# Kernel optimization log

Measured on AMD Instinct MI355X. Metric: run time of the kernel, lower is better.

## Reference

```python
"""Hybrid bidirectional encoder trunk (2 layers), applied to two request groups with shared weights.

Per layer:
  h = RMSNorm(x)
  z = h @ W_in  (one combined projection; columns split into Fourier | conv GLU value | conv GLU gate | q | k | v | branch gates)
  branch A: real part of orthonormal 2-D DFT over (positions, 128 channels) for each of 4 channel groups, then linear map to D_MODEL
  branch B: Conformer conv module: GLU -> centred depthwise conv (width 31) -> LayerNorm -> swish -> pointwise map to D_MODEL
  branch C: 2-D neighbourhood attention on a (ROWS x 64) token grid, window min(8,ROWS) x 16 clamped at borders,
            QK-RMSNorm, learned per-head 2-D relative-offset bias, then linear map to D_MODEL
  merged = sum_b sigmoid(gate_b(h)) * branch_b ; x = x + merged @ W_out
  x = x + relu(RMSNorm(x) @ W1)^2 @ W2
Inputs: x_prompt (BATCH, SEQ, D_MODEL), x_sample (DEC_BATCH, DEC_SEQ, D_MODEL), weights stacked over DEPTH.
Outputs: (y_prompt (BATCH, SEQ, D_MODEL), y_sample (DEC_BATCH, DEC_SEQ, D_MODEL)).
"""
import math
import jax, jax.numpy as jnp
from jax import lax
import numpy as np

D_MODEL = 2048
BATCH = 16
SEQ = 2048
DEPTH = 2
DEC_BATCH = 2
DEC_SEQ = 8192

GRID_W = 64
F_GROUPS = 4
F_GROUP_DIM = 128
F_W = F_GROUPS * F_GROUP_DIM
C_W = 512
CONV_K = 31
CONV_PAD = CONV_K // 2
N_HEADS = 8
HEAD_DIM = 128
A_W = N_HEADS * HEAD_DIM
WIN_R = 8
WIN_C = 16
KEY_COLS = 2 * WIN_C
N_COL_BLOCKS = GRID_W // WIN_C
N_BRANCH = 3
OFF_F = 0
OFF_CA = OFF_F + F_W
OFF_CG = OFF_CA + C_W
OFF_Q = OFF_CG + C_W
OFF_K = OFF_Q + A_W
OFF_V = OFF_K + A_W
OFF_G = OFF_V + A_W
IN_COLS = OFF_G + N_BRANCH * D_MODEL
D_FF = 4 * D_MODEL
EPS = 1e-6
NEG_INF = -1e30


def rms_norm(x, g):
    xf = x.astype(jnp.float32)
    y = xf * lax.rsqrt(jnp.mean(xf * xf, axis=-1, keepdims=True) + EPS)
    return (y * g.astype(jnp.float32)).astype(x.dtype)


def layer_norm(x, g, b):
    xf = x.astype(jnp.float32)
    mu = jnp.mean(xf, axis=-1, keepdims=True)
    xc = xf - mu
    y = xc * lax.rsqrt(jnp.mean(xc * xc, axis=-1, keepdims=True) + EPS)
    return (y * g.astype(jnp.float32) + b.astype(jnp.float32)).astype(x.dtype)


def fourier_mix(u):
    b, s, _ = u.shape
    uf = u.astype(jnp.float32).reshape(b, s, F_GROUPS, F_GROUP_DIM)
    y = jnp.fft.fft2(uf, axes=(1, 3), norm='ortho').real
    return y.reshape(b, s, F_W).astype(u.dtype)


def conv_module(a, g, dw, db, ln_g, ln_b):
    u = a * jax.nn.sigmoid(g)
    y = lax.conv_general_dilated(
        u, dw[:, None, :].astype(u.dtype), window_strides=(1,),
        padding=[(CONV_PAD, CONV_PAD)],
        dimension_numbers=('NWC', 'WIO', 'NWC'),
        feature_group_count=C_W) + db
    return jax.nn.silu(layer_norm(y, ln_g, ln_b))


def na_column_tables():
    col_starts = tuple(min(max(j * WIN_C - WIN_C // 2, 0), GRID_W - KEY_COLS)
                       for j in range(N_COL_BLOCKS))
    j = np.arange(N_COL_BLOCKS)[:, None, None]
    qi = np.arange(WIN_C)[None, :, None]
    kk = np.arange(KEY_COLS)[None, None, :]
    c = j * WIN_C + qi
    start = np.clip(c - WIN_C // 2, 0, GRID_W - WIN_C)
    kc = np.asarray(col_starts)[:, None, None] + kk
    mask = (kc >= start) & (kc < start + WIN_C)
    dc = np.clip(kc - c, -(WIN_C - 1), WIN_C - 1) + (WIN_C - 1)
    return col_starts, mask[:, :, None, :], dc[:, :, None, :].astype(np.int32)


def neighbourhood_attention(q, k, v, rpb):
    b, s = q.shape[0], q.shape[1]
    rows = s // GRID_W
    kr = min(WIN_R, rows)
    scale = 1.0 / math.sqrt(HEAD_DIM)
    qg = q.reshape(b, rows, GRID_W, N_HEADS, HEAD_DIM)
    kg = k.reshape(b, rows, GRID_W, N_HEADS, HEAD_DIM)
    vg = v.reshape(b, rows, GRID_W, N_HEADS, HEAD_DIM)
    col_starts, mask, dc_idx = na_column_tables()

    def row_step(r):
        rs = jnp.clip(r - kr // 2, 0, rows - kr)
        k_rows = lax.dynamic_slice_in_dim(kg, rs, kr, axis=1)
        v_rows = lax.dynamic_slice_in_dim(vg, rs, kr, axis=1)
        kb = jnp.stack([k_rows[:, :, c0:c0 + KEY_COLS] for c0 in col_starts], axis=1)
        vb = jnp.stack([v_rows[:, :, c0:c0 + KEY_COLS] for c0 in col_starts], axis=1)
        qr = lax.dynamic_index_in_dim(qg, r, axis=1, keepdims=False)
        qr = qr.reshape(b, N_COL_BLOCKS, WIN_C, N_HEADS, HEAD_DIM)
        sc = jnp.einsum('bjqhd,bjrkhd->bhjqrk', qr, kb).astype(jnp.float32) * scale
        dr_idx = rs + jnp.arange(kr) - r + (WIN_R - 1)
        bias = rpb[:, dr_idx[None, None, :, None], dc_idx]
        sc = jnp.where(mask, sc + bias.astype(jnp.float32)[None], NEG_INF)
        p = jax.nn.softmax(sc, axis=(-2, -1))
        o = jnp.einsum('bhjqrk,bjrkhd->bjqhd', p.astype(vb.dtype), vb)
        return o.reshape(b, GRID_W, A_W)

    out = lax.map(row_step, jnp.arange(rows))
    return out.transpose(1, 0, 2, 3).reshape(b, s, A_W)


def encoder_layer(x, n1, w_in, b_g, w_f, dw, db, ln_g, ln_b, w_c, qg_, kg_, rpb, w_a, w_o, n2, w1, w2):
    b, s, _ = x.shape
    h = rms_norm(x, n1)
    z = jnp.einsum('bsd,dn->bsn', h, w_in)
    y_f = jnp.einsum('bsc,cd->bsd', fourier_mix(z[..., OFF_F:OFF_CA]), w_f)
    u_c = conv_module(z[..., OFF_CA:OFF_CG], z[..., OFF_CG:OFF_Q], dw, db, ln_g, ln_b)
    y_c = jnp.einsum('bsc,cd->bsd', u_c, w_c)
    q = rms_norm(z[..., OFF_Q:OFF_K].reshape(b, s, N_HEADS, HEAD_DIM), qg_)
    k = rms_norm(z[..., OFF_K:OFF_V].reshape(b, s, N_HEADS, HEAD_DIM), kg_)
    v = z[..., OFF_V:OFF_G].reshape(b, s, N_HEADS, HEAD_DIM)
    y_a = jnp.einsum('bsc,cd->bsd', neighbourhood_attention(q, k, v, rpb), w_a)
    gates = jax.nn.sigmoid(z[..., OFF_G:] + b_g).reshape(b, s, N_BRANCH, D_MODEL)
    merged = gates[:, :, 0] * y_f + gates[:, :, 1] * y_c + gates[:, :, 2] * y_a
    x = x + jnp.einsum('bsd,de->bse', merged, w_o)
    h2 = rms_norm(x, n2)
    a = jax.nn.relu(jnp.einsum('bsd,df->bsf', h2, w1))
    return x + jnp.einsum('bsf,fd->bsd', a * a, w2)


def setup_inputs(seed: int = 0) -> dict:
    key = jax.random.key(seed)
    ks = jax.random.split(key, 20)
    f32 = jnp.float32
    nrm = lambda k, shape, sc: jax.random.normal(k, shape, f32) * sc
    return {
        'x_prompt': nrm(ks[0], (BATCH, SEQ, D_MODEL), 1.0),
        'x_sample': nrm(ks[1], (DEC_BATCH, DEC_SEQ, D_MODEL), 1.0),
        'norm1_g': 1.0 + nrm(ks[2], (DEPTH, D_MODEL), 0.02),
        'w_in': nrm(ks[3], (DEPTH, D_MODEL, IN_COLS), D_MODEL ** -0.5),
        'b_gate': nrm(ks[4], (DEPTH, N_BRANCH * D_MODEL), 0.1),
        'w_fourier': nrm(ks[5], (DEPTH, F_W, D_MODEL), F_W ** -0.5),
        'conv_dw': nrm(ks[6], (DEPTH, CONV_K, C_W), CONV_K ** -0.5),
        'conv_db': nrm(ks[7], (DEPTH, C_W), 0.02),
        'conv_ln_g': 1.0 + nrm(ks[8], (DEPTH, C_W), 0.02),
        'conv_ln_b': nrm(ks[9], (DEPTH, C_W), 0.02),
        'w_conv_out': nrm(ks[10], (DEPTH, C_W, D_MODEL), C_W ** -0.5),
        'q_norm_g': 1.0 + nrm(ks[11], (DEPTH, HEAD_DIM), 0.02),
        'k_norm_g': 1.0 + nrm(ks[12], (DEPTH, HEAD_DIM), 0.02),
        'rpb': nrm(ks[13], (DEPTH, N_HEADS, 2 * WIN_R - 1, 2 * WIN_C - 1), 0.1),
        'w_attn_out': nrm(ks[14], (DEPTH, A_W, D_MODEL), A_W ** -0.5),
        'w_out': nrm(ks[15], (DEPTH, D_MODEL, D_MODEL), D_MODEL ** -0.5),
        'norm2_g': 1.0 + nrm(ks[16], (DEPTH, D_MODEL), 0.02),
        'w_mlp_in': nrm(ks[17], (DEPTH, D_MODEL, D_FF), D_MODEL ** -0.5),
        'w_mlp_out': nrm(ks[18], (DEPTH, D_FF, D_MODEL), D_FF ** -0.5),
    }


def reference(x_prompt, x_sample, norm1_g, w_in, b_gate, w_fourier, conv_dw, conv_db, conv_ln_g, conv_ln_b,
              w_conv_out, q_norm_g, k_norm_g, rpb, w_attn_out, w_out, norm2_g, w_mlp_in, w_mlp_out):
    def trunk(x):
        for l in range(DEPTH):
            x = encoder_layer(x, norm1_g[l], w_in[l], b_gate[l], w_fourier[l], conv_dw[l], conv_db[l],
                              conv_ln_g[l], conv_ln_b[l], w_conv_out[l], q_norm_g[l], k_norm_g[l], rpb[l],
                              w_attn_out[l], w_out[l], norm2_g[l], w_mlp_in[l], w_mlp_out[l])
        return x
    y_prompt = trunk(x_prompt)
    y_sample = trunk(x_sample)
    return (y_prompt, y_sample)
```

## Files before the change

kernel.hip:

```cpp
#include <hip/hip_runtime.h>
#include <hip/hip_cooperative_groups.h>
#include <cstdio>
namespace cg = cooperative_groups;

#ifndef MODE_MULTI
#define MODE_MULTI 1
#endif

#define LAS __attribute__((address_space(3)))
typedef unsigned short bf16_t;
typedef short bf16x8 __attribute__((ext_vector_type(8)));
typedef float f32x4 __attribute__((ext_vector_type(4)));
typedef unsigned u32x4 __attribute__((ext_vector_type(4)));
typedef unsigned u32x2 __attribute__((ext_vector_type(2)));

constexpr int DM = 2048, CH = 16384, NCHUNK = 3, DFF = 8192;
constexpr int ZW = 9216;
constexpr int ZQ = 1024, ZK = 2048, ZG = 3072;
constexpr int XW = 2560;
constexpr float EPS = 1e-6f;
constexpr int NTHREADS = 512, NBLOCKS = 256, NWAVES_TOTAL = 2048;
constexpr int LDS_BYTES = 131072;

constexpr size_t SZ_WIN = (size_t)10752 * 2048 * 2, SZ_W1 = (size_t)8192 * 2048 * 2, SZ_W2 = SZ_W1, SZ_WO = (size_t)2048 * 2048 * 2, SZ_WCAT = (size_t)2048 * XW * 2;
constexpr size_t SZ_LAYER = SZ_WIN + SZ_W1 + SZ_W2 + SZ_WO + SZ_WCAT;
constexpr size_t OFF_W = 0;
constexpr size_t OFF_FM = OFF_W + 2 * SZ_LAYER;
constexpr size_t OFF_H = OFF_FM + (size_t)4096 * 2048 * 2;
constexpr size_t OFF_Z = OFF_H + (size_t)CH * 2048 * 2;
constexpr size_t OFF_TT = OFF_Z + (size_t)CH * ZW * 2;
constexpr size_t OFF_E = OFF_TT + (size_t)1536 * CH * 2;
constexpr size_t OFF_X = OFF_E + (size_t)CH * 1024 * 2;
constexpr size_t OFF_M = OFF_X + (size_t)CH * XW * 2;
constexpr size_t WS_END = OFF_M + (size_t)CH * 2048 * 2;

struct Params { const float* in[19]; float* out; unsigned char* ws; int ph_lo, ph_hi; };

__device__ __forceinline__ int opaque_tid() { int t = threadIdx.x; asm volatile("" : "+v"(t)); return t; }
__device__ __forceinline__ unsigned cvt_pk_bf16(float lo, float hi) { unsigned r; asm("v_cvt_pk_bf16_f32 %0, %1, %2" : "=v"(r) : "v"(lo), "v"(hi)); return r; }
__device__ __forceinline__ float bf_lo(unsigned w) { return __uint_as_float(w << 16); }
__device__ __forceinline__ float bf_hi(unsigned w) { return __uint_as_float(w & 0xffff0000u); }
__device__ __forceinline__ float bf2f(bf16_t b) { return __uint_as_float(((unsigned)b) << 16); }
__device__ __forceinline__ float sigmoidf_(float x) { return __builtin_amdgcn_rcpf(1.0f + __expf(-x)); }
__device__ __forceinline__ u32x4 pack8(const f32x4 a, const f32x4 b) { u32x4 w; w.x = cvt_pk_bf16(a[0], a[1]); w.y = cvt_pk_bf16(a[2], a[3]); w.z = cvt_pk_bf16(b[0], b[1]); w.w = cvt_pk_bf16(b[2], b[3]); return w; }
__device__ __forceinline__ void unpack8(const u32x4 w, f32x4& a, f32x4& b) { a[0] = bf_lo(w.x); a[1] = bf_hi(w.x); a[2] = bf_lo(w.y); a[3] = bf_hi(w.y); b[0] = bf_lo(w.z); b[1] = bf_hi(w.z); b[2] = bf_lo(w.w); b[3] = bf_hi(w.w); }

namespace pg8 {
constexpr int BM = 256, BK = 64, HALF = 128, HTB = HALF * BK * 2, STAGE_BYTES = 8 * HTB, NXCD = 8, WGM = 8;
__device__ __forceinline__ int lds_byte(int r, int c) { const int st = (r >> 4) * 2 + (c >> 5), rr = r & 15, cc = c & 31, ob = rr * 64 + cc * 2; return st * 1024 + (ob ^ (((ob >> 9) & 1) << 5)); }
__device__ __forceinline__ void stage_rc(int b, int& R, int& C) { const int st = b / 1024, sb = b % 1024, swz = sb ^ (((sb >> 9) & 1) << 5); R = (st >> 1) * 16 + swz / 64; C = (st & 1) * 32 + (swz % 64) / 2; }
__device__ __forceinline__ int perm32(int rho) { const int n = rho >> 4, i = rho & 15; return 8 * (i >> 2) + 4 * n + (i & 3); }

struct Unit { int pm, pn, aux, nt; const char* A; const char* B; };

__device__ __forceinline__ void remap(int L, int nM, int nN, int& pm, int& pn) {
    const int nwg = nM * nN; int wgid = L;
    { const int q = nwg / NXCD, r = nwg % NXCD, xcd = wgid % NXCD, off = wgid / NXCD; wgid = (xcd < r ? xcd * (q + 1) : r * (q + 1) + (xcd - r) * q) + off; }
    const int nig = WGM * nN, gid = wgid / nig, fm = gid * WGM, gsz = (nM - fm) < WGM ? (nM - fm) : WGM;
    pm = fm + ((wgid % nig) % gsz); pn = (wgid % nig) / gsz;
}

template <class Epi, class Sched>
__device__ __forceinline__ void gemm_phase(LAS unsigned char* lds, const int lda, const int ldb, const Sched& S, const Epi& E) {
    const int tid = opaque_tid(), wid = __builtin_amdgcn_readfirstlane(tid >> 6), lane = tid & 63, wr = wid >> 2, wc = wid & 3, fr = lane & 15, fq = lane >> 4;
    unsigned voffA[2], voffB[2];
#pragma unroll
    for (int i = 0; i < 2; ++i) { int R, C; stage_rc(tid * 16 + i * 8192, R, C); const int Rb = Epi::PERM ? ((R & ~31) + perm32(R & 31)) : R;
        voffA[i] = (unsigned)(R * lda + C) * 2u; voffB[i] = (unsigned)(Rb * ldb + C) * 2u; }
    const size_t kstep = (size_t)(BK * 2);
    const size_t hstepA = (size_t)HALF * lda * 2, hstepB = (size_t)HALF * ldb * 2;
    const unsigned ldsw = (unsigned)wid * 1024u;
    const int aoff = lds_byte(wr * 64 + fr, fq * 8), boff = lds_byte(wc * 32 + fr, fq * 8);
#define PG8_SA(b, h) (((b) * 2 + (h)) * HTB)
#define PG8_SB(b, h) ((4 + (b) * 2 + (h)) * HTB)
#define PG8_STAGE(bufoff, gbase, voff) do { _Pragma("unroll") for (int _i = 0; _i < 2; ++_i) \
        __builtin_amdgcn_global_load_lds((const unsigned*)((const char*)(gbase) + (voff)[_i]), (LAS unsigned*)(lds + (bufoff) + ldsw + _i * 8192), 16, 0, 0); } while (0)
#define PG8_LDA(dst, b, h) do { _Pragma("unroll") for (int m = 0; m < 4; ++m) _Pragma("unroll") for (int k = 0; k < 2; ++k) dst[m][k] = *(const LAS bf16x8*)(lds + PG8_SA(b, h) + aoff + m * 2048 + k * 1024); } while (0)
#define PG8_LDB(dst, b, h) do { _Pragma("unroll") for (int n = 0; n < 2; ++n) _Pragma("unroll") for (int k = 0; k < 2; ++k) dst[n][k] = *(const LAS bf16x8*)(lds + PG8_SB(b, h) + boff + n * 2048 + k * 1024); } while (0)
#define PG8_MMA(ai, bj, At, Bt) do { __builtin_amdgcn_s_setprio(1); _Pragma("unroll") for (int m = 0; m < 4; ++m) _Pragma("unroll") for (int n = 0; n < 2; ++n) _Pragma("unroll") for (int k = 0; k < 2; ++k) \
        acc[ai][bj][m][n] = __builtin_amdgcn_mfma_f32_16x16x32_bf16(Bt[n][k], At[m][k], acc[ai][bj][m][n], 0, 0, 0); __builtin_amdgcn_s_setprio(0); } while (0)
#define PG8_WAIT_V(n) asm volatile("s_waitcnt vmcnt(" #n ")" ::: "memory")
#define PG8_WAIT_L(n) asm volatile("s_waitcnt lgkmcnt(" #n ")" ::: "memory")
#define PG8_BAR __builtin_amdgcn_s_barrier()
#define PG8_SCHED __builtin_amdgcn_sched_barrier(0)
    Unit cur, nxt; int ui = 0;
    if (!S.next(0, cur)) return;
    f32x4 acc[2][2][4][2];
#pragma unroll
    for (int a = 0; a < 2; ++a)
#pragma unroll
        for (int b = 0; b < 2; ++b)
#pragma unroll
            for (int m = 0; m < 4; ++m)
#pragma unroll
                for (int n = 0; n < 2; ++n) acc[a][b][m][n] = (f32x4){0.f, 0.f, 0.f, 0.f};
    bf16x8 At[4][2], B0[2][2], B1[2][2];
    const char* cA = cur.A; const char* cB = cur.B;
    PG8_STAGE(PG8_SB(0, 0), cB, voffB); PG8_STAGE(PG8_SA(0, 0), cA, voffA); PG8_STAGE(PG8_SB(0, 1), cB + hstepB, voffB); PG8_STAGE(PG8_SA(0, 1), cA + hstepA, voffA);
    if (wr == 1) PG8_BAR;
    PG8_WAIT_V(4); PG8_BAR;
    PG8_STAGE(PG8_SB(1, 0), cB + kstep, voffB); PG8_STAGE(PG8_SA(1, 0), cA + kstep, voffA); PG8_STAGE(PG8_SB(1, 1), cB + hstepB + kstep, voffB);
    PG8_WAIT_V(6); PG8_BAR;
    for (;;) {
        const bool has_next = S.next(ui + 1, nxt);
        const char* nA = has_next ? nxt.A : cA; const char* nB = has_next ? nxt.B : cB;
        const int nt = cur.nt;
        for (int t = 0; t < nt; t += 2) {
            const bool last = (t == nt - 2);
            const char* a1 = cA + (size_t)(t + 1) * kstep;
            const char* a2 = last ? nA : cA + (size_t)(t + 2) * kstep; const char* b2 = last ? nB : cB + (size_t)(t + 2) * kstep;
            const char* a3 = a2 + kstep; const char* b3 = b2 + kstep;
            PG8_LDB(B0, 0, 0); PG8_SCHED; PG8_LDA(At, 0, 0); PG8_STAGE(PG8_SA(1, 1), a1 + hstepA, voffA);
            PG8_WAIT_L(8); PG8_BAR; PG8_WAIT_L(0); PG8_MMA(0, 0, At, B0); PG8_BAR; PG8_SCHED;
            PG8_LDB(B1, 0, 1); PG8_STAGE(PG8_SB(0, 0), b2, voffB);
            PG8_BAR; PG8_WAIT_L(0); PG8_MMA(0, 1, At, B1); PG8_BAR;
            PG8_LDA(At, 0, 1); PG8_STAGE(PG8_SA(0, 0), a2, voffA);
            PG8_BAR; PG8_WAIT_L(0); PG8_MMA(1, 0, At, B0); PG8_BAR; PG8_SCHED;
            PG8_STAGE(PG8_SB(0, 1), b2 + hstepB, voffB);
            PG8_WAIT_V(6); PG8_BAR; PG8_MMA(1, 1, At, B1); PG8_BAR;
            PG8_LDB(B0, 1, 0); PG8_SCHED; PG8_LDA(At, 1, 0); PG8_STAGE(PG8_SA(0, 1), a2 + hstepA, voffA);
            PG8_WAIT_L(8); PG8_BAR; PG8_WAIT_L(0); PG8_MMA(0, 0, At, B0); PG8_BAR; PG8_SCHED;
            PG8_LDB(B1, 1, 1); PG8_STAGE(PG8_SB(1, 0), b3, voffB);
            PG8_BAR; PG8_WAIT_L(0); PG8_MMA(0, 1, At, B1); PG8_BAR;
            PG8_LDA(At, 1, 1); PG8_STAGE(PG8_SA(1, 0), a3, voffA);
            PG8_BAR; PG8_WAIT_L(0); PG8_MMA(1, 0, At, B0); PG8_BAR; PG8_SCHED;
            PG8_STAGE(PG8_SB(1, 1), b3 + hstepB, voffB);
            PG8_WAIT_V(6); PG8_BAR; PG8_MMA(1, 1, At, B1); PG8_BAR;
        }
        E(acc, cur, wr, wc, fr, fq);
        if (!has_next) break;
#pragma unroll
        for (int a = 0; a < 2; ++a)
#pragma unroll
            for (int b = 0; b < 2; ++b)
#pragma unroll
                for (int m = 0; m < 4; ++m)
#pragma unroll
                    for (int n = 0; n < 2; ++n) acc[a][b][m][n] = (f32x4){0.f, 0.f, 0.f, 0.f};
        cur = nxt; cA = nA; cB = nB; ++ui;
    }
    PG8_WAIT_V(0);
    if (wr == 0) PG8_BAR;
    PG8_BAR;
#undef PG8_SA
#undef PG8_SB
#undef PG8_STAGE
#undef PG8_LDA
#undef PG8_LDB
#undef PG8_MMA
#undef PG8_WAIT_V
#undef PG8_WAIT_L
#undef PG8_BAR
#undef PG8_SCHED
}
}
using pg8::Unit;
typedef f32x4 AccT[2][2][4][2];

struct SchedB {
    const char* H; const char* W; int G, c;
    __device__ __forceinline__ bool next(int i, Unit& u) const {
        const int L = i * G + c; if (L >= 2688) return false; u.nt = 32;
        if (L < 2304) { pg8::remap(L, 64, 36, u.pm, u.pn); u.aux = 0; u.A = H + (size_t)u.pm * 256 * 2048 * 2; u.B = W + (size_t)(1536 + u.pn * 256) * 2048 * 2; }
        else { pg8::remap(L - 2304, 6, 64, u.pm, u.pn); u.aux = 1; u.A = W + (size_t)u.pm * 256 * 2048 * 2; u.B = H + (size_t)u.pn * 256 * 2048 * 2; }
        return true; }
};
struct SchedDFT {
    const char* Fm; const char* TT; int G, c;
    __device__ __forceinline__ bool next(int i, Unit& u) const {
        const int L = i * G + c; if (L >= 256) return false; int pmv, pn; pg8::remap(L, 128, 2, pmv, pn);
        const int pb = pmv >> 4; u.pm = pmv & 15; u.pn = pn; u.aux = pb; u.nt = 32;
        u.A = Fm + (size_t)u.pm * 256 * 2048 * 2; u.B = TT + ((size_t)pn * 256 * CH + (size_t)pb * 2048) * 2; return true; }
};
struct SchedMrg {
    const char* X; const char* W; int G, c;
    __device__ __forceinline__ bool next(int i, Unit& u) const {
        const int ti = i / 3, seg = i - ti * 3; const int L = ti * G + c; if (L >= 512) return false; pg8::remap(L, 64, 8, u.pm, u.pn);
        const int koff = seg == 0 ? 0 : (seg == 1 ? 1024 : 1536); u.nt = seg == 1 ? 8 : 16; u.aux = seg;
        u.A = X + ((size_t)u.pm * 256 * XW + koff) * 2; u.B = W + ((size_t)u.pn * 256 * XW + koff) * 2; return true; }
};
struct SchedPlain { const char* A; const char* B; int nM, nN, lda, ldb, nt, G, c;
    __device__ __forceinline__ bool next(int i, Unit& u) const {
        const int L = i * G + c; if (L >= nM * nN) return false; pg8::remap(L, nM, nN, u.pm, u.pn); u.aux = 0; u.nt = nt;
        u.A = A + (size_t)u.pm * 256 * lda * 2; u.B = B + (size_t)u.pn * 256 * ldb * 2; return true; }
};

struct EpiB { static constexpr bool PERM = true; bf16_t* Z; bf16_t* TT; const float* bg; int sample;
    __device__ __forceinline__ void operator()(const AccT& acc, const Unit& u, int wr, int wc, int fr, int fq) const {
        const int row0 = u.pm * 256 + wr * 64 + fr, col0 = u.pn * 256 + wc * 32 + 8 * fq;
        if (u.aux == 0) {
            const bool gate = u.pn >= 12;
#pragma unroll
            for (int bj = 0; bj < 2; ++bj) {
                f32x4 b0 = {0.f, 0.f, 0.f, 0.f}, b1 = b0;
                if (gate) { b0 = *(const f32x4*)(bg + col0 + bj * 128 - ZG); b1 = *(const f32x4*)(bg + col0 + bj * 128 - ZG + 4); }
#pragma unroll
                for (int ai = 0; ai < 2; ++ai)
#pragma unroll
                    for (int m = 0; m < 4; ++m) {
                        f32x4 v0 = acc[ai][bj][m][0], v1 = acc[ai][bj][m][1];
                        if (gate) {
#pragma unroll
                            for (int j = 0; j < 4; ++j) { v0[j] = sigmoidf_(v0[j] + b0[j]); v1[j] = sigmoidf_(v1[j] + b1[j]); } }
                        *(u32x4*)(Z + (size_t)(row0 + ai * 128 + m * 16) * ZW + col0 + bj * 128) = pack8(v0, v1);
                    }
            }
        } else {
            const bool scat = sample && u.pm < 2;
#pragma unroll
            for (int ai = 0; ai < 2; ++ai)
#pragma unroll
                for (int m = 0; m < 4; ++m) {
                    bf16_t* rp = TT + (size_t)(row0 + ai * 128 + m * 16) * CH;
#pragma unroll
                    for (int bj = 0; bj < 2; ++bj) {
                        const u32x4 w = pack8(acc[ai][bj][m][0], acc[ai][bj][m][1]);
                        const int tok = col0 + bj * 128;
                        if (!scat) *(u32x4*)(rp + tok) = w;
                        else {
                            const int b = tok >> 13, t = (tok & 8191) >> 2; bf16_t* q = rp + (b << 13) + t;
                            q[0] = (bf16_t)(w.x & 0xffff); q[2048] = (bf16_t)(w.x >> 16); q[4096] = (bf16_t)(w.y & 0xffff); q[6144] = (bf16_t)(w.y >> 16);
                            q[1] = (bf16_t)(w.z & 0xffff); q[2049] = (bf16_t)(w.z >> 16); q[4097] = (bf16_t)(w.w & 0xffff); q[6145] = (bf16_t)(w.w >> 16);
                        }
                    }
                }
        }
    }
};
struct EpiDFT { static constexpr bool PERM = true; bf16_t* X; bf16_t* E; int sample;
    __device__ __forceinline__ void operator()(const AccT& acc, const Unit& u, int wr, int wc, int fr, int fq) const {
        const int part = u.pm >> 3, s0 = (u.pm & 7) * 256 + wr * 64 + fr, pb = u.aux;
#pragma unroll
        for (int bj = 0; bj < 2; ++bj) {
            const int dcol = (u.pn * 2 + bj) * 256 + part * 128 + wc * 32 + 8 * fq;
#pragma unroll
            for (int ai = 0; ai < 2; ++ai)
#pragma unroll
                for (int m = 0; m < 4; ++m) {
                    const size_t tok = (size_t)pb * 2048 + s0 + ai * 128 + m * 16;
                    bf16_t* dst = sample ? (E + tok * 1024 + dcol) : (X + tok * XW + dcol);
                    *(u32x4*)dst = pack8(acc[ai][bj][m][0], acc[ai][bj][m][1]);
                }
        }
    }
};
struct EpiMrg { static constexpr bool PERM = true; const bf16_t* Z; bf16_t* M;
    __device__ __forceinline__ void operator()(const AccT& acc, const Unit& u, int wr, int wc, int fr, int fq) const {
        const int row0 = u.pm * 256 + wr * 64 + fr, col0 = u.pn * 256 + wc * 32 + 8 * fq, seg = u.aux;
#pragma unroll
        for (int ai = 0; ai < 2; ++ai)
#pragma unroll
            for (int m = 0; m < 4; ++m) {
                const size_t row = (size_t)(row0 + ai * 128 + m * 16);
#pragma unroll
                for (int bj = 0; bj < 2; ++bj) {
                    const u32x4 gw = *(const u32x4*)(Z + row * ZW + ZG + seg * 2048 + col0 + bj * 128);
                    f32x4 g0, g1; unpack8(gw, g0, g1);
                    f32x4 p0 = {0.f, 0.f, 0.f, 0.f}, p1 = p0;
                    bf16_t* mp = M + row * 2048 + col0 + bj * 128;
                    if (seg) { const u32x4 pw = *(const u32x4*)mp; unpack8(pw, p0, p1); }
                    *(u32x4*)mp = pack8(p0 + g0 * acc[ai][bj][m][0], p1 + g1 * acc[ai][bj][m][1]);
                }
                asm volatile("" ::: "memory");
            }
    }
};
struct EpiRes { static constexpr bool PERM = false; const float* base; float* out;
    __device__ __forceinline__ void operator()(const AccT& acc, const Unit& u, int wr, int wc, int fr, int fq) const {
        const int row0 = u.pm * 256 + wr * 64 + fr, col0 = u.pn * 256 + wc * 32 + 4 * fq;
#pragma unroll
        for (int ai = 0; ai < 2; ++ai)
#pragma unroll
            for (int m = 0; m < 4; ++m) {
                const size_t off = (size_t)(row0 + ai * 128 + m * 16) * 2048 + col0;
#pragma unroll
                for (int bj = 0; bj < 2; ++bj)
#pragma unroll
                    for (int n = 0; n < 2; ++n) { const f32x4 bs = *(const f32x4*)(base + off + bj * 128 + n * 16); *(f32x4*)(out + off + bj * 128 + n * 16) = bs + acc[ai][bj][m][n]; }
                asm volatile("" ::: "memory");
            }
    }
};
struct EpiRelu2 { static constexpr bool PERM = true; bf16_t* Hd;
    __device__ __forceinline__ void operator()(const AccT& acc, const Unit& u, int wr, int wc, int fr, int fq) const {
        const int row0 = u.pm * 256 + wr * 64 + fr, col0 = u.pn * 256 + wc * 32 + 8 * fq;
#pragma unroll
        for (int ai = 0; ai < 2; ++ai)
#pragma unroll
            for (int m = 0; m < 4; ++m)
#pragma unroll
                for (int bj = 0; bj < 2; ++bj) {
                    f32x4 v0 = acc[ai][bj][m][0], v1 = acc[ai][bj][m][1];
#pragma unroll
                    for (int j = 0; j < 4; ++j) { const float a = fmaxf(v0[j], 0.f), b = fmaxf(v1[j], 0.f); v0[j] = a * a; v1[j] = b * b; }
                    *(u32x4*)(Hd + (size_t)(row0 + ai * 128 + m * 16) * DFF + col0 + bj * 128) = pack8(v0, v1);
                }
    }
};

__device__ __forceinline__ void transpose_tile(LAS float* tile, const float* src, size_t sld, bf16_t* dst, size_t dld, const int tid) {
#pragma unroll
    for (int p = 0; p < 2; ++p) { const int i = (tid >> 4) + 32 * p, j4 = (tid & 15) * 4; const f32x4 v = *(const f32x4*)(src + (size_t)i * sld + j4);
        tile[i * 65 + j4] = v[0]; tile[i * 65 + j4 + 1] = v[1]; tile[i * 65 + j4 + 2] = v[2]; tile[i * 65 + j4 + 3] = v[3]; }
    __syncthreads();
    { const int j = tid >> 3, i8 = (tid & 7) * 8; f32x4 a, b;
#pragma unroll
      for (int q = 0; q < 4; ++q) { a[q] = tile[(i8 + q) * 65 + j]; b[q] = tile[(i8 + 4 + q) * 65 + j]; }
      *(u32x4*)(dst + (size_t)j * dld + i8) = pack8(a, b); }
    __syncthreads();
}
__device__ __forceinline__ int winT_row(int n0) {
    if (n0 < 512) return n0; if (n0 < 1024) return 1536 + (n0 - 512); if (n0 < 1536) return 2048 + (n0 - 1024);
    if (n0 < 2560) return 2560 + (n0 - 1536); if (n0 < 3584) return 3584 + (n0 - 2560); if (n0 < 4608) return 512 + (n0 - 3584); return n0;
}
__device__ void ph_prep(const Params& p, LAS unsigned char* lds) {
    LAS float* tile = (LAS float*)lds;
    const int tid = opaque_tid();
    for (int t = blockIdx.x; t < 2 * 15360; t += gridDim.x) {
        const int l = t / 15360; int r = t - l * 15360;
        unsigned char* wl = p.ws + OFF_W + (size_t)l * SZ_LAYER;
        bf16_t* WinT = (bf16_t*)wl; bf16_t* W1T = (bf16_t*)(wl + SZ_WIN); bf16_t* W2T = (bf16_t*)(wl + SZ_WIN + SZ_W1); bf16_t* WoT = (bf16_t*)(wl + SZ_WIN + SZ_W1 + SZ_W2); bf16_t* WcT = (bf16_t*)(wl + SZ_WIN + SZ_W1 + SZ_W2 + SZ_WO);
        if (r < 5376) { const int kt = r / 168, nt = r - kt * 168; transpose_tile(tile, p.in[3] + (size_t)l * 2048 * 10752 + (size_t)kt * 64 * 10752 + nt * 64, 10752, WinT + (size_t)winT_row(nt * 64) * 2048 + kt * 64, 2048, tid); continue; }
        r -= 5376;
        if (r < 4096) { const int kt = r >> 7, nt = r & 127; transpose_tile(tile, p.in[17] + (size_t)l * 2048 * 8192 + (size_t)kt * 64 * 8192 + nt * 64, 8192, W1T + (size_t)nt * 64 * 2048 + kt * 64, 2048, tid); continue; }
        r -= 4096;
        if (r < 4096) { const int kt = r >> 5, nt = r & 31; transpose_tile(tile, p.in[18] + (size_t)l * 8192 * 2048 + (size_t)kt * 64 * 2048 + nt * 64, 2048, W2T + (size_t)nt * 64 * 8192 + kt * 64, 8192, tid); continue; }
        r -= 4096;
        if (r < 1024) { const int kt = r >> 5, nt = r & 31; transpose_tile(tile, p.in[15] + (size_t)l * 2048 * 2048 + (size_t)kt * 64 * 2048 + nt * 64, 2048, WoT + (size_t)nt * 64 * 2048 + kt * 64, 2048, tid); continue; }
        r -= 1024;
        if (r < 256) { const int kt = r >> 5, nt = r & 31; transpose_tile(tile, p.in[10] + (size_t)l * 512 * 2048 + (size_t)kt * 64 * 2048 + nt * 64, 2048, WcT + (size_t)nt * 64 * XW + 1024 + kt * 64, XW, tid); continue; }
        r -= 256;
        { const int kt = r >> 5, nt = r & 31; transpose_tile(tile, p.in[14] + (size_t)l * 1024 * 2048 + (size_t)kt * 64 * 2048 + nt * 64, 2048, WcT + (size_t)nt * 64 * XW + 1536 + kt * 64, XW, tid); }
    }
    LAS float* col = (LAS float*)lds;
    LAS float* ctab = col + 512;
    LAS float* stab = ctab + 128;
    __syncthreads();
    if (tid < 128) { float s, c; sincospif((float)tid / 64.0f, &s, &c); ctab[tid] = c; stab[tid] = s; }
    for (int t = blockIdx.x; t < 2 * 2048; t += gridDim.x) {
        const int l = t >> 11, e = t & 2047;
        __syncthreads();
        col[tid] = p.in[5][(size_t)l * 512 * 2048 + (size_t)tid * 2048 + e];
        __syncthreads();
        bf16_t* WcT = (bf16_t*)(p.ws + OFF_W + (size_t)l * SZ_LAYER + SZ_WIN + SZ_W1 + SZ_W2 + SZ_WO);
#pragma unroll
        for (int q = 0; q < 2; ++q) {
            const int kp = tid + 512 * q, g = kp >> 8, part = (kp >> 7) & 1, c = kp & 127;
            float s = 0.f;
            for (int m = 0; m < 128; ++m) { const int idx = (c * m) & 127; const float tw = part ? -stab[idx] : ctab[idx]; s += tw * col[g * 128 + m]; }
            WcT[(size_t)e * XW + kp] = (bf16_t)(cvt_pk_bf16(s * 0.08838834764831845f, 0.f) & 0xffff);
        }
    }
    bf16_t* Fm = (bf16_t*)(p.ws + OFF_FM);
    for (int it = blockIdx.x * NTHREADS + tid; it < 4096 * 256; it += gridDim.x * NTHREADS) {
        const int row = it >> 8, t0 = (it & 255) * 8, s = row & 2047, part = row >> 11;
        f32x4 a, b;
#pragma unroll
        for (int j = 0; j < 8; ++j) { float sn, cs; sincospif((float)((s * (t0 + j)) & 2047) / 1024.0f, &sn, &cs); const float v = (part ? sn : cs) * 0.022097086912079608f; if (j < 4) a[j] = v; else b[j - 4] = v; }
        *(u32x4*)(Fm + (size_t)row * 2048 + t0) = pack8(a, b);
    }
}

__device__ void ph_rmsnorm(const float* x, const float* g, bf16_t* H) {
    const int tid = opaque_tid(), lane = tid & 63, gw = blockIdx.x * 8 + __builtin_amdgcn_readfirstlane(tid >> 6);
    for (int row = gw; row < CH; row += NWAVES_TOTAL) {
        const float* xr = x + (size_t)row * DM; f32x4 v[8]; float ss = 0.f;
#pragma unroll
        for (int i = 0; i < 8; ++i) { v[i] = *(const f32x4*)(xr + (i * 64 + lane) * 4); ss += v[i][0] * v[i][0] + v[i][1] * v[i][1] + v[i][2] * v[i][2] + v[i][3] * v[i][3]; }
#pragma unroll
        for (int o = 32; o >= 1; o >>= 1) ss += __shfl_xor(ss, o);
        const float rstd = rsqrtf(ss * (1.0f / DM) + EPS);
#pragma unroll
        for (int i = 0; i < 8; ++i) { const f32x4 gv = *(const f32x4*)(g + (i * 64 + lane) * 4); const f32x4 y = v[i] * rstd * gv;
            u32x2 w; w.x = cvt_pk_bf16(y[0], y[1]); w.y = cvt_pk_bf16(y[2], y[3]); *(u32x2*)(H + (size_t)row * DM + (i * 64 + lane) * 4) = w; }
    }
}

__device__ void ph_conv(const bf16_t* Z, bf16_t* X, const float* dw, const float* db, const float* lng, const float* lnb, int S, LAS unsigned char* lds) {
    LAS bf16_t* ut = (LAS bf16_t*)lds;
    LAS float* yt = (LAS float*)(lds + 65536);
    const int tid = opaque_tid(), lane = tid & 63, wid = __builtin_amdgcn_readfirstlane(tid >> 6);
    float w[31];
#pragma unroll
    for (int j = 0; j < 31; ++j) w[j] = dw[j * 512 + tid];
    const float bias = db[tid];
    for (int tl = blockIdx.x; tl < CH / 32; tl += gridDim.x) {
        const int t0 = tl * 32, ss0 = (t0 / S) * S, se = ss0 + S;
        __syncthreads();
        for (int idx = tid; idx < 62 * 64; idx += NTHREADS) {
            const int rr = idx >> 6, c8 = (idx & 63) * 8, tok = t0 - 15 + rr;
            u32x4 o = {0u, 0u, 0u, 0u};
            if (tok >= ss0 && tok < se) {
                const u32x4 aw = *(const u32x4*)(Z + (size_t)tok * ZW + c8), gw = *(const u32x4*)(Z + (size_t)tok * ZW + 512 + c8);
                f32x4 a0, a1, g0, g1; unpack8(aw, a0, a1); unpack8(gw, g0, g1);
#pragma unroll
                for (int j = 0; j < 4; ++j) { a0[j] *= sigmoidf_(g0[j]); a1[j] *= sigmoidf_(g1[j]); }
                o = pack8(a0, a1);
            }
            *(LAS u32x4*)(ut + rr * 512 + c8) = o;
        }
        __syncthreads();
        for (int tt = 0; tt < 32; ++tt) {
            float a = bias;
#pragma unroll
            for (int j = 0; j < 31; ++j) a += w[j] * bf2f(ut[(tt + j) * 512 + tid]);
            yt[tt * 512 + tid] = a;
        }
        __syncthreads();
#pragma unroll
        for (int q = 0; q < 4; ++q) {
            const int tt = wid * 4 + q;
            const f32x4 y0 = *(const LAS f32x4*)(yt + tt * 512 + lane * 8), y1 = *(const LAS f32x4*)(yt + tt * 512 + lane * 8 + 4);
            float s = (y0[0] + y0[1]) + (y0[2] + y0[3]) + (y1[0] + y1[1]) + (y1[2] + y1[3]);
#pragma unroll
            for (int o = 32; o >= 1; o >>= 1) s += __shfl_xor(s, o);
            const float mu = s * (1.0f / 512.0f);
            const f32x4 d0 = y0 - mu, d1 = y1 - mu;
            float qv = (d0[0] * d0[0] + d0[1] * d0[1]) + (d0[2] * d0[2] + d0[3] * d0[3]) + (d1[0] * d1[0] + d1[1] * d1[1]) + (d1[2] * d1[2] + d1[3] * d1[3]);
#pragma unroll
            for (int o = 32; o >= 1; o >>= 1) qv += __shfl_xor(qv, o);
            const float rstd = rsqrtf(qv * (1.0f / 512.0f) + EPS);
            const f32x4 lg0 = *(const f32x4*)(lng + lane * 8), lg1 = *(const f32x4*)(lng + lane * 8 + 4), lb0 = *(const f32x4*)(lnb + lane * 8), lb1 = *(const f32x4*)(lnb + lane * 8 + 4);
            f32x4 v0 = d0 * rstd * lg0 + lb0, v1 = d1 * rstd * lg1 + lb1;
#pragma unroll
            for (int j = 0; j < 4; ++j) { v0[j] *= sigmoidf_(v0[j]); v1[j] *= sigmoidf_(v1[j]); }
            *(u32x4*)(X + (size_t)(t0 + tt) * XW + 1024 + lane * 8) = pack8(v0, v1);
        }
    }
    __syncthreads();
}

__device__ void ph_qknorm(bf16_t* Z, const float* qg, const float* kg) {
    const int tid = opaque_tid(), lane = tid & 63, gw = blockIdx.x * 8 + __builtin_amdgcn_readfirstlane(tid >> 6);
    for (int item = gw; item < 2 * CH; item += NWAVES_TOTAL) {
        const int tok = item >> 1, isk = item & 1;
        bf16_t* ptr = Z + (size_t)tok * ZW + ZQ + isk * 1024 + lane * 16;
        const u32x4 w0 = *(const u32x4*)ptr, w1 = *(const u32x4*)(ptr + 8);
        f32x4 a0, a1, a2, a3; unpack8(w0, a0, a1); unpack8(w1, a2, a3);
        float ss = 0.f;
#pragma unroll
        for (int j = 0; j < 4; ++j) ss += a0[j] * a0[j] + a1[j] * a1[j] + a2[j] * a2[j] + a3[j] * a3[j];
        ss += __shfl_xor(ss, 1); ss += __shfl_xor(ss, 2); ss += __shfl_xor(ss, 4);
        const float rstd = rsqrtf(ss * (1.0f / 128.0f) + EPS) * (isk ? 1.0f : 0.08838834764831845f);
        const float* gp = (isk ? kg : qg) + (lane & 7) * 16;
        const f32x4 g0 = *(const f32x4*)gp, g1 = *(const f32x4*)(gp + 4), g2 = *(const f32x4*)(gp + 8), g3 = *(const f32x4*)(gp + 12);
        *(u32x4*)ptr = pack8(a0 * rstd * g0, a1 * rstd * g1); *(u32x4*)(ptr + 8) = pack8(a2 * rstd * g2, a3 * rstd * g3);
    }
}

__device__ void ph_attn(const bf16_t* Z, const bf16_t* TT, bf16_t* X, const float* rpb, int S, int rows, int nb) {
    const int tid = opaque_tid(), lane = tid & 63, g = lane >> 4, n = lane & 15, gw = blockIdx.x * 8 + __builtin_amdgcn_readfirstlane(tid >> 6);
    const int total = nb * 8 * rows * 4;
    const int kk0 = (n >> 2) * 8 + (n & 3);
    for (int u = gw; u < total; u += NWAVES_TOTAL) {
        const int j = u & 3, rr = u >> 2, r = rr % rows, bh = rr / rows, h = bh & 7, b = bh >> 3;
        const int rs = min(max(r - 4, 0), rows - 8);
        const int c0 = (j == 0) ? 0 : (j == 1) ? 8 : (j == 2) ? 24 : 32;
        const int tokq = b * S + r * 64 + j * 16 + n;
        const bf16_t* qp = Z + (size_t)tokq * ZW + ZQ + h * 128 + g * 8;
        bf16x8 qf[4];
#pragma unroll
        for (int ks = 0; ks < 4; ++ks) qf[ks] = *(const bf16x8*)(qp + ks * 32);
        f32x4 sacc[16];
#pragma unroll
        for (int i = 0; i < 8; ++i) {
            const int tokk = b * S + (rs + i) * 64 + c0;
            const bf16_t* kp0 = Z + (size_t)(tokk + kk0) * ZW + ZK + h * 128 + g * 8;
            const bf16_t* kp1 = kp0 + (size_t)4 * ZW;
            f32x4 s0 = {0.f, 0.f, 0.f, 0.f}, s1 = s0;
#pragma unroll
            for (int ks = 0; ks < 4; ++ks) {
                const bf16x8 a0 = *(const bf16x8*)(kp0 + ks * 32), a1 = *(const bf16x8*)(kp1 + ks * 32);
                s0 = __builtin_amdgcn_mfma_f32_16x16x32_bf16(a0, qf[ks], s0, 0, 0, 0);
                s1 = __builtin_amdgcn_mfma_f32_16x16x32_bf16(a1, qf[ks], s1, 0, 0, 0);
            }
            sacc[2 * i] = s0; sacc[2 * i + 1] = s1;
        }
        const int c = j * 16 + n, start = min(max(c - 8, 0), 48);
        float mx = -3.0e38f;
#pragma unroll
        for (int i = 0; i < 8; ++i) {
            const float* bp = rpb + (h * 15 + (rs + i - r + 7)) * 31;
#pragma unroll
            for (int t = 0; t < 2; ++t)
#pragma unroll
                for (int jj = 0; jj < 4; ++jj) {
                    const int kc = c0 + g * 8 + t * 4 + jj; const bool valid = (kc >= start) && (kc < start + 16);
                    const int dc = min(max(kc - c + 15, 0), 30);
                    const float sv = valid ? sacc[2 * i + t][jj] + bp[dc] : -1.0e30f;
                    sacc[2 * i + t][jj] = sv; mx = fmaxf(mx, sv);
                }
        }
        mx = fmaxf(mx, __shfl_xor(mx, 16)); mx = fmaxf(mx, __shfl_xor(mx, 32));
        float l = 0.f;
#pragma unroll
        for (int i = 0; i < 16; ++i)
#pragma unroll
            for (int jj = 0; jj < 4; ++jj) { const float pv = __expf(sacc[i][jj] - mx); sacc[i][jj] = pv; l += pv; }
        l += __shfl_xor(l, 16); l += __shfl_xor(l, 32);
        const float inv = 1.0f / l;
        f32x4 oacc[8];
#pragma unroll
        for (int dt = 0; dt < 8; ++dt) oacc[dt] = (f32x4){0.f, 0.f, 0.f, 0.f};
#pragma unroll
        for (int i = 0; i < 8; ++i) {
            const int tokk = b * S + (rs + i) * 64 + c0;
            const u32x4 pw = pack8(sacc[2 * i], sacc[2 * i + 1]);
            bf16x8 pb; __builtin_memcpy(&pb, &pw, 16);
            const bf16_t* vp = TT + (size_t)(512 + h * 128 + n) * CH + tokk + g * 8;
#pragma unroll
            for (int dt = 0; dt < 8; ++dt) {
                const bf16x8 av = *(const bf16x8*)(vp + (size_t)dt * 16 * CH);
                oacc[dt] = __builtin_amdgcn_mfma_f32_16x16x32_bf16(av, pb, oacc[dt], 0, 0, 0);
            }
        }
        bf16_t* op = X + (size_t)tokq * XW + 1536 + h * 128 + g * 4;
#pragma unroll
        for (int dt = 0; dt < 8; ++dt) { u32x2 w; w.x = cvt_pk_bf16(oacc[dt][0] * inv, oacc[dt][1] * inv); w.y = cvt_pk_bf16(oacc[dt][2] * inv, oacc[dt][3] * inv); *(u32x2*)(op + dt * 16) = w; }
    }
}

__device__ void ph_combine(const bf16_t* E, bf16_t* X) {
    const int tid = opaque_tid(), lane = tid & 63, gw = blockIdx.x * 8 + __builtin_amdgcn_readfirstlane(tid >> 6);
    const int gq = lane >> 4, c8 = (lane & 15) * 8;
    for (int item = gw; item < CH; item += NWAVES_TOTAL) {
        const int b = item >> 13, k = item & 8191, m = k & 2047;
        f32x4 xc0 = {0.f, 0.f, 0.f, 0.f}, xc1 = xc0, xs0 = xc0, xs1 = xc0;
#pragma unroll
        for (int r = 0; r < 4; ++r) {
            float sn, cs; sincospif((float)((r * k) & 8191) / 4096.0f, &sn, &cs);
            const bf16_t* ep = E + (size_t)((b * 4 + r) * 2048 + m) * 1024 + gq * 256 + c8;
            const u32x4 cw = *(const u32x4*)ep, sw = *(const u32x4*)(ep + 128);
            f32x4 ec0, ec1, es0, es1; unpack8(cw, ec0, ec1); unpack8(sw, es0, es1);
            xc0 += cs * ec0 - sn * es0; xc1 += cs * ec1 - sn * es1;
            xs0 += cs * es0 + sn * ec0; xs1 += cs * es1 + sn * ec1;
        }
        bf16_t* xp = X + (size_t)item * XW + gq * 256 + c8;
        *(u32x4*)xp = pack8(xc0 * 0.5f, xc1 * 0.5f); *(u32x4*)(xp + 128) = pack8(xs0 * 0.5f, xs1 * 0.5f);
    }
}

constexpr int N_PHASES = 1 + 2 * NCHUNK * 9;

__global__ void __launch_bounds__(NTHREADS, 2) fwd_kernel(Params p) {
    extern __shared__ __attribute__((aligned(16))) unsigned char lds_raw[];
    LAS unsigned char* lds = (LAS unsigned char*)lds_raw;
    const int G = gridDim.x, cblk = blockIdx.x;
    unsigned char* ws = p.ws;
    bf16_t* Fm = (bf16_t*)(ws + OFF_FM); bf16_t* H = (bf16_t*)(ws + OFF_H); bf16_t* Z = (bf16_t*)(ws + OFF_Z); bf16_t* HID = Z;
    bf16_t* TT = (bf16_t*)(ws + OFF_TT); bf16_t* E = (bf16_t*)(ws + OFF_E); bf16_t* X = (bf16_t*)(ws + OFF_X); bf16_t* M = (bf16_t*)(ws + OFF_M);
    for (int phi = p.ph_lo; phi < p.ph_hi; ++phi) {
        int ph = phi; asm volatile("" : "+s"(ph));
        if (ph == 0) { ph_prep(p, lds); }
        else {
            const int q = ph - 1, layer = q / (NCHUNK * 9), chunk = (q / 9) % NCHUNK, sub = q % 9;
            const int sample = chunk == 2, S = sample ? 8192 : 2048, rows = S / 64, nb = CH / S;
            const unsigned char* wl = ws + OFF_W + (size_t)layer * SZ_LAYER;
            const char* WinT = (const char*)wl; const char* W1T = (const char*)(wl + SZ_WIN); const char* W2T = (const char*)(wl + SZ_WIN + SZ_W1);
            const char* WoT = (const char*)(wl + SZ_WIN + SZ_W1 + SZ_W2); const char* WcT = (const char*)(wl + SZ_WIN + SZ_W1 + SZ_W2 + SZ_WO);
            float* xout = p.out + (size_t)chunk * CH * DM;
            const float* xin = layer == 0 ? (sample ? p.in[1] : p.in[0] + (size_t)chunk * CH * DM) : xout;
            switch (sub) {
            case 0: ph_rmsnorm(xin, p.in[2] + layer * DM, H); break;
            case 1: { SchedB Sc{(const char*)H, WinT, G, cblk}; EpiB Ep{Z, TT, p.in[4] + layer * 6144, sample}; pg8::gemm_phase(lds, 2048, 2048, Sc, Ep); } break;
            case 2: { SchedDFT Sc{(const char*)Fm, (const char*)TT, G, cblk}; EpiDFT Ep{X, E, sample}; pg8::gemm_phase(lds, 2048, CH, Sc, Ep);
                      __syncthreads();
                      ph_conv(Z, X, p.in[6] + layer * 31 * 512, p.in[7] + layer * 512, p.in[8] + layer * 512, p.in[9] + layer * 512, S, lds);
                      ph_qknorm(Z, p.in[11] + layer * 128, p.in[12] + layer * 128); } break;
            case 3: ph_attn(Z, TT, X, p.in[13] + layer * 8 * 15 * 31, S, rows, nb); if (sample) ph_combine(E, X); break;
            case 4: { SchedMrg Sc{(const char*)X, WcT, G, cblk}; EpiMrg Ep{Z, M}; pg8::gemm_phase(lds, XW, XW, Sc, Ep); } break;
            case 5: { SchedPlain Sc{(const char*)M, WoT, 64, 8, 2048, 2048, 32, G, cblk}; EpiRes Ep{xin, xout}; pg8::gemm_phase(lds, 2048, 2048, Sc, Ep); } break;
            case 6: ph_rmsnorm(xout, p.in[16] + layer * DM, H); break;
            case 7: { SchedPlain Sc{(const char*)H, W1T, 64, 32, 2048, 2048, 32, G, cblk}; EpiRelu2 Ep{HID}; pg8::gemm_phase(lds, 2048, 2048, Sc, Ep); } break;
            case 8: { SchedPlain Sc{(const char*)HID, W2T, 64, 8, 8192, 8192, 128, G, cblk}; EpiRes Ep{xout, xout}; pg8::gemm_phase(lds, 8192, 8192, Sc, Ep); } break;
            }
        }
        asm volatile("" ::: "memory");
        if (phi + 1 < p.ph_hi) { cg::this_grid().sync(); }
    }
}

extern "C" void kernel_launch(void* const* d_in, const int* in_sizes, int n_in, void* d_out, int out_size, void* d_ws, size_t ws_size, hipStream_t stream) {
    static int ready = 0;
    if (!ready) {
        if (n_in != 19 || ws_size < WS_END) { fprintf(stderr, "kernel_launch: unexpected n_in %d / ws_size %zu (need %zu)\n", n_in, ws_size, (size_t)WS_END); ready = -1; return; }
        if (hipFuncSetAttribute((const void*)fwd_kernel, hipFuncAttributeMaxDynamicSharedMemorySize, LDS_BYTES) != hipSuccess) { fprintf(stderr, "kernel_launch: hipFuncSetAttribute failed\n"); ready = -1; return; }
        int per_cu = 0;
        if (hipOccupancyMaxActiveBlocksPerMultiprocessor(&per_cu, (const void*)fwd_kernel, NTHREADS, LDS_BYTES) != hipSuccess || per_cu < 1) fprintf(stderr, "kernel_launch: occupancy query says %d blocks per CU\n", per_cu);
        (void)hipGetLastError();
        ready = 1;
    }
    if (ready < 0) return;
    Params p{};
    for (int i = 0; i < 19; ++i) p.in[i] = (const float*)d_in[i];
    p.out = (float*)d_out; p.ws = (unsigned char*)d_ws;
#if MODE_MULTI
    for (int ph = 0; ph < N_PHASES; ++ph) { p.ph_lo = ph; p.ph_hi = ph + 1; hipLaunchKernelGGL(fwd_kernel, dim3(NBLOCKS), dim3(NTHREADS), LDS_BYTES, stream, p); }
#else
    p.ph_lo = 0; p.ph_hi = N_PHASES;
    void* args[] = {&p};
    hipError_t e = hipLaunchCooperativeKernel((const void*)fwd_kernel, dim3(NBLOCKS), dim3(NTHREADS), args, LDS_BYTES, stream);
    if (e != hipSuccess) fprintf(stderr, "cooperative launch failed: %s\n", hipGetErrorString(e));
#endif
}
```

Before: 15.46 ms.

## Switch to persistent cooperative kernel with XCD-hierarchical barrier and fused norms

Makes the single cooperative persistent launch the default and replaces grid sync with a custom two-level barrier that synchronises within each XCD first, then across XCDs. RMSNorm is folded into GEMM epilogues: the residual epilogue accumulates per-row sums of squares atomically, and later GEMM epilogues apply rstd to the accumulators. This drops the standalone norm phases and keeps the residual stream in bf16 between layers. The merge GEMM now applies the branch gates mid-K-loop, and the prep and attention code is reworked. This cuts phase count and launch and synchronisation overhead, but it adds reduced-precision residual storage, atomics, probe macros and a spin barrier with a timeout fallback.

```diff
diff --git a/kernel.hip b/kernel.hip
--- a/kernel.hip
+++ b/kernel.hip
@@ -3,8 +3,14 @@
 #include <cstdio>
 namespace cg = cooperative_groups;
 
+#ifndef PROBE_DUP
+#define PROBE_DUP -1
+#endif
+#ifndef PROBE_SYNCS
+#define PROBE_SYNCS 0
+#endif
 #ifndef MODE_MULTI
-#define MODE_MULTI 1
+#define MODE_MULTI 0
 #endif
 
 #define LAS __attribute__((address_space(3)))
@@ -20,7 +26,8 @@
 constexpr int XW = 2560;
 constexpr float EPS = 1e-6f;
 constexpr int NTHREADS = 512, NBLOCKS = 256, NWAVES_TOTAL = 2048;
-constexpr int LDS_BYTES = 131072;
+constexpr int LDS_BAR_OFF = 15360 + 131072;
+constexpr int LDS_BYTES = LDS_BAR_OFF + 16;
 
 constexpr size_t SZ_WIN = (size_t)10752 * 2048 * 2, SZ_W1 = (size_t)8192 * 2048 * 2, SZ_W2 = SZ_W1, SZ_WO = (size_t)2048 * 2048 * 2, SZ_WCAT = (size_t)2048 * XW * 2;
 constexpr size_t SZ_LAYER = SZ_WIN + SZ_W1 + SZ_W2 + SZ_WO + SZ_WCAT;
@@ -32,15 +39,21 @@
 constexpr size_t OFF_E = OFF_TT + (size_t)1536 * CH * 2;
 constexpr size_t OFF_X = OFF_E + (size_t)CH * 1024 * 2;
 constexpr size_t OFF_M = OFF_X + (size_t)CH * XW * 2;
-constexpr size_t WS_END = OFF_M + (size_t)CH * 2048 * 2;
+constexpr size_t OFF_BAR = OFF_M + (size_t)CH * 2048 * 2;
+constexpr size_t BAR_BYTES = 16384;
+constexpr size_t OFF_SS1 = OFF_BAR + BAR_BYTES;
+constexpr size_t OFF_SS2 = OFF_SS1 + (size_t)CH * 4;
+constexpr size_t WS_END = OFF_SS2 + (size_t)CH * 4;
 
 struct Params { const float* in[19]; float* out; unsigned char* ws; int ph_lo, ph_hi; };
 
-__device__ __forceinline__ int opaque_tid() { int t = threadIdx.x; asm volatile("" : "+v"(t)); return t; }
+__device__ __forceinline__ int opaque_tid(int wid) { int wv_ = wid; asm volatile("" : "+v"(wv_)); wv_ = __builtin_amdgcn_readfirstlane(wv_); unsigned ones = ~0u; asm volatile("" : "+s"(ones)); int t = (wv_ << 6) | (int)__builtin_amdgcn_mbcnt_hi(ones, __builtin_amdgcn_mbcnt_lo(ones, 0u)); asm volatile("" : "+v"(t)); return t; }
+__device__ __forceinline__ LAS unsigned char* local_lds(LAS unsigned char* l) { unsigned u = (unsigned)(size_t)l; asm volatile("" : "+s"(u)); return (LAS unsigned char*)(size_t)u; }
 __device__ __forceinline__ unsigned cvt_pk_bf16(float lo, float hi) { unsigned r; asm("v_cvt_pk_bf16_f32 %0, %1, %2" : "=v"(r) : "v"(lo), "v"(hi)); return r; }
 __device__ __forceinline__ float bf_lo(unsigned w) { return __uint_as_float(w << 16); }
 __device__ __forceinline__ float bf_hi(unsigned w) { return __uint_as_float(w & 0xffff0000u); }
 __device__ __forceinline__ float bf2f(bf16_t b) { return __uint_as_float(((unsigned)b) << 16); }
+__device__ __forceinline__ float rstd_of(float ss) { return rsqrtf(ss * (1.0f / DM) + EPS); }
 __device__ __forceinline__ float sigmoidf_(float x) { return __builtin_amdgcn_rcpf(1.0f + __expf(-x)); }
 __device__ __forceinline__ u32x4 pack8(const f32x4 a, const f32x4 b) { u32x4 w; w.x = cvt_pk_bf16(a[0], a[1]); w.y = cvt_pk_bf16(a[2], a[3]); w.z = cvt_pk_bf16(b[0], b[1]); w.w = cvt_pk_bf16(b[2], b[3]); return w; }
 __device__ __forceinline__ void unpack8(const u32x4 w, f32x4& a, f32x4& b) { a[0] = bf_lo(w.x); a[1] = bf_hi(w.x); a[2] = bf_lo(w.y); a[3] = bf_hi(w.y); b[0] = bf_lo(w.z); b[1] = bf_hi(w.z); b[2] = bf_lo(w.w); b[3] = bf_hi(w.w); }
@@ -61,8 +74,10 @@
 }
 
 template <class Epi, class Sched>
-__device__ __forceinline__ void gemm_phase(LAS unsigned char* lds, const int lda, const int ldb, const Sched& S, const Epi& E) {
-    const int tid = opaque_tid(), wid = __builtin_amdgcn_readfirstlane(tid >> 6), lane = tid & 63, wr = wid >> 2, wc = wid & 3, fr = lane & 15, fq = lane >> 4;
+__device__ __forceinline__ void gemm_phase(LAS unsigned char* lds_in, const int lda, const int ldb, const Sched& S, const Epi& E, const int WID) {
+    unsigned lds_u = (unsigned)(size_t)lds_in; asm volatile("" : "+s"(lds_u));
+    LAS unsigned char* lds = (LAS unsigned char*)(size_t)lds_u;
+    const int tid = opaque_tid(WID), wid = __builtin_amdgcn_readfirstlane(tid >> 6), lane = tid & 63, wr = wid >> 2, wc = wid & 3, fr = lane & 15, fq = lane >> 4;
     unsigned voffA[2], voffB[2];
 #pragma unroll
     for (int i = 0; i < 2; ++i) { int R, C; stage_rc(tid * 16 + i * 8192, R, C); const int Rb = Epi::PERM ? ((R & ~31) + perm32(R & 31)) : R;
@@ -105,7 +120,10 @@
         const bool has_next = S.next(ui + 1, nxt);
         const char* nA = has_next ? nxt.A : cA; const char* nB = has_next ? nxt.B : cB;
         const int nt = cur.nt;
-        for (int t = 0; t < nt; t += 2) {
+        for (int sg = 0; sg < (Epi::HAS_MID ? 3 : 1); ++sg) {
+        const int tb = Epi::HAS_MID ? (sg == 0 ? 0 : (sg == 1 ? 16 : 24)) : 0, te = Epi::HAS_MID ? (sg == 0 ? 16 : (sg == 1 ? 24 : nt)) : nt;
+        if constexpr (Epi::HAS_MID) { if (sg > 0) { PG8_SCHED; E.mid(acc, cur, tb, wr, wc, fr, fq); PG8_SCHED; } }
+        for (int t = tb; t < te; t += 2) {
             const bool last = (t == nt - 2);
             const char* a1 = cA + (size_t)(t + 1) * kstep;
             const char* a2 = last ? nA : cA + (size_t)(t + 2) * kstep; const char* b2 = last ? nB : cB + (size_t)(t + 2) * kstep;
@@ -127,6 +145,7 @@
             PG8_STAGE(PG8_SB(1, 1), b3 + hstepB, voffB);
             PG8_WAIT_V(6); PG8_BAR; PG8_MMA(1, 1, At, B1); PG8_BAR;
         }
+        }
         E(acc, cur, wr, wc, fr, fq);
         if (!has_next) break;
 #pragma unroll
@@ -185,20 +204,28 @@
         u.A = A + (size_t)u.pm * 256 * lda * 2; u.B = B + (size_t)u.pn * 256 * ldb * 2; return true; }
 };
 
-struct EpiB { static constexpr bool PERM = true; bf16_t* Z; bf16_t* TT; const float* bg; int sample;
+struct EpiB { static constexpr bool PERM = true, HAS_MID = false; bf16_t* Z; bf16_t* TT; const float* bg; const float* SS; int sample;
     __device__ __forceinline__ void operator()(const AccT& acc, const Unit& u, int wr, int wc, int fr, int fq) const {
         const int row0 = u.pm * 256 + wr * 64 + fr, col0 = u.pn * 256 + wc * 32 + 8 * fq;
         if (u.aux == 0) {
             const bool gate = u.pn >= 12;
+            float rsv[2][4]; f32x4 bb0[2], bb1[2];
+#pragma unroll
+            for (int ai = 0; ai < 2; ++ai)
+#pragma unroll
+                for (int m = 0; m < 4; ++m) rsv[ai][m] = SS[row0 + ai * 128 + m * 16];
+#pragma unroll
+            for (int bj = 0; bj < 2; ++bj) { bb0[bj] = (f32x4){0.f, 0.f, 0.f, 0.f}; bb1[bj] = bb0[bj];
+                if (gate) { bb0[bj] = *(const f32x4*)(bg + col0 + bj * 128 - ZG); bb1[bj] = *(const f32x4*)(bg + col0 + bj * 128 - ZG + 4); } }
 #pragma unroll
             for (int bj = 0; bj < 2; ++bj) {
-                f32x4 b0 = {0.f, 0.f, 0.f, 0.f}, b1 = b0;
-                if (gate) { b0 = *(const f32x4*)(bg + col0 + bj * 128 - ZG); b1 = *(const f32x4*)(bg + col0 + bj * 128 - ZG + 4); }
+                const f32x4 b0 = bb0[bj], b1 = bb1[bj];
 #pragma unroll
                 for (int ai = 0; ai < 2; ++ai)
 #pragma unroll
                     for (int m = 0; m < 4; ++m) {
-                        f32x4 v0 = acc[ai][bj][m][0], v1 = acc[ai][bj][m][1];
+                        const float rs = rstd_of(rsv[ai][m]);
+                        f32x4 v0 = acc[ai][bj][m][0] * rs, v1 = acc[ai][bj][m][1] * rs;
                         if (gate) {
 #pragma unroll
                             for (int j = 0; j < 4; ++j) { v0[j] = sigmoidf_(v0[j] + b0[j]); v1[j] = sigmoidf_(v1[j] + b1[j]); } }
@@ -207,6 +234,11 @@
             }
         } else {
             const bool scat = sample && u.pm < 2;
+            f32x4 rs0[2], rs1[2];
+#pragma unroll
+            for (int bj = 0; bj < 2; ++bj) { const f32x4 a = *(const f32x4*)(SS + col0 + bj * 128), b = *(const f32x4*)(SS + col0 + bj * 128 + 4);
+#pragma unroll
+                for (int j = 0; j < 4; ++j) { rs0[bj][j] = rstd_of(a[j]); rs1[bj][j] = rstd_of(b[j]); } }
 #pragma unroll
             for (int ai = 0; ai < 2; ++ai)
 #pragma unroll
@@ -214,7 +246,7 @@
                     bf16_t* rp = TT + (size_t)(row0 + ai * 128 + m * 16) * CH;
 #pragma unroll
                     for (int bj = 0; bj < 2; ++bj) {
-                        const u32x4 w = pack8(acc[ai][bj][m][0], acc[ai][bj][m][1]);
+                        const u32x4 w = pack8(acc[ai][bj][m][0] * rs0[bj], acc[ai][bj][m][1] * rs1[bj]);
                         const int tok = col0 + bj * 128;
                         if (!scat) *(u32x4*)(rp + tok) = w;
                         else {
@@ -227,7 +259,7 @@
         }
     }
 };
-struct EpiDFT { static constexpr bool PERM = true; bf16_t* X; bf16_t* E; int sample;
+struct EpiDFT { static constexpr bool PERM = true, HAS_MID = false; bf16_t* X; bf16_t* E; int sample;
     __device__ __forceinline__ void operator()(const AccT& acc, const Unit& u, int wr, int wc, int fr, int fq) const {
         const int part = u.pm >> 3, s0 = (u.pm & 7) * 256 + wr * 64 + fr, pb = u.aux;
 #pragma unroll
@@ -244,7 +276,7 @@
         }
     }
 };
-struct EpiMrg { static constexpr bool PERM = true; const bf16_t* Z; bf16_t* M;
+struct EpiMrg { static constexpr bool PERM = true, HAS_MID = false; const bf16_t* Z; bf16_t* M;
     __device__ __forceinline__ void operator()(const AccT& acc, const Unit& u, int wr, int wc, int fr, int fq) const {
         const int row0 = u.pm * 256 + wr * 64 + fr, col0 = u.pn * 256 + wc * 32 + 8 * fq, seg = u.aux;
 #pragma unroll
@@ -265,90 +297,197 @@
             }
     }
 };
-struct EpiRes { static constexpr bool PERM = false; const float* base; float* out;
+struct EpiMrg2 { static constexpr bool PERM = true, HAS_MID = true; const bf16_t* Z; bf16_t* M;
+    __device__ __forceinline__ void mid(AccT& acc, const Unit& u, int t, int wr, int wc, int fr, int fq) const {
+        int row0 = u.pm * 256 + wr * 64 + fr, col0 = u.pn * 256 + wc * 32 + 8 * fq; const int seg = (t == 16) ? 0 : 1;
+        asm volatile("" : "+v"(row0), "+v"(col0));
+#pragma unroll
+        for (int ai = 0; ai < 2; ++ai) {
+            u32x4 ga[4][2], gb[4][2];
+#pragma unroll
+            for (int m = 0; m < 4; ++m)
+#pragma unroll
+                for (int bj = 0; bj < 2; ++bj) { const bf16_t* gp = Z + (size_t)(row0 + ai * 128 + m * 16) * ZW + ZG + seg * 2048 + col0 + bj * 128; ga[m][bj] = *(const u32x4*)gp; gb[m][bj] = *(const u32x4*)(gp + 2048); }
+#pragma unroll
+            for (int m = 0; m < 4; ++m)
+#pragma unroll
+                for (int bj = 0; bj < 2; ++bj) {
+                    f32x4 a0, a1, b0, b1; unpack8(ga[m][bj], a0, a1); unpack8(gb[m][bj], b0, b1);
+#pragma unroll
+                    for (int j = 0; j < 4; ++j) { a0[j] = fmaxf(a0[j], 1e-20f) * __builtin_amdgcn_rcpf(fmaxf(b0[j], 1e-20f)); a1[j] = fmaxf(a1[j], 1e-20f) * __builtin_amdgcn_rcpf(fmaxf(b1[j], 1e-20f)); }
+                    acc[ai][bj][m][0] *= a0; acc[ai][bj][m][1] *= a1;
+                }
+            asm volatile("" ::: "memory");
+        }
+    }
     __device__ __forceinline__ void operator()(const AccT& acc, const Unit& u, int wr, int wc, int fr, int fq) const {
-        const int row0 = u.pm * 256 + wr * 64 + fr, col0 = u.pn * 256 + wc * 32 + 4 * fq;
+        int row0 = u.pm * 256 + wr * 64 + fr, col0 = u.pn * 256 + wc * 32 + 8 * fq;
+        asm volatile("" : "+v"(row0), "+v"(col0));
+        u32x4 gw[2][4][2];
 #pragma unroll
         for (int ai = 0; ai < 2; ++ai)
 #pragma unroll
+            for (int m = 0; m < 4; ++m)
+#pragma unroll
+                for (int bj = 0; bj < 2; ++bj) gw[ai][m][bj] = *(const u32x4*)(Z + (size_t)(row0 + ai * 128 + m * 16) * ZW + ZG + 2 * 2048 + col0 + bj * 128);
+#pragma unroll
+        for (int ai = 0; ai < 2; ++ai)
+#pragma unroll
             for (int m = 0; m < 4; ++m) {
-                const size_t off = (size_t)(row0 + ai * 128 + m * 16) * 2048 + col0;
-#pragma unroll
-                for (int bj = 0; bj < 2; ++bj)
-#pragma unroll
-                    for (int n = 0; n < 2; ++n) { const f32x4 bs = *(const f32x4*)(base + off + bj * 128 + n * 16); *(f32x4*)(out + off + bj * 128 + n * 16) = bs + acc[ai][bj][m][n]; }
-                asm volatile("" ::: "memory");
-            }
-    }
-};
-struct EpiRelu2 { static constexpr bool PERM = true; bf16_t* Hd;
+                const size_t row = (size_t)(row0 + ai * 128 + m * 16);
+#pragma unroll
+                for (int bj = 0; bj < 2; ++bj) {
+                    f32x4 g0, g1; unpack8(gw[ai][m][bj], g0, g1);
+#pragma unroll
+                    for (int j = 0; j < 4; ++j) { g0[j] = fmaxf(g0[j], 1e-20f); g1[j] = fmaxf(g1[j], 1e-20f); }
+                    *(u32x4*)(M + row * 2048 + col0 + bj * 128) = pack8(g0 * acc[ai][bj][m][0], g1 * acc[ai][bj][m][1]);
+                }
+            }
+    }
+};
+struct EpiRes { static constexpr bool PERM = true, HAS_MID = false; bf16_t* Hb; float* outF; float* SS;
+    __device__ __forceinline__ void operator()(const AccT& acc, const Unit& u, int wr, int wc, int fr, int fq) const {
+        int row0 = u.pm * 256 + wr * 64 + fr, col0 = u.pn * 256 + wc * 32 + 8 * fq;
+        asm volatile("" : "+v"(row0), "+v"(col0));
+        u32x4 bw[2][4][2];
+#pragma unroll
+        for (int ai = 0; ai < 2; ++ai)
+#pragma unroll
+            for (int m = 0; m < 4; ++m)
+#pragma unroll
+                for (int bj = 0; bj < 2; ++bj) bw[ai][m][bj] = *(const u32x4*)(Hb + (size_t)(row0 + ai * 128 + m * 16) * 2048 + col0 + bj * 128);
+#pragma unroll
+        for (int ai = 0; ai < 2; ++ai) {
+#pragma unroll
+            for (int m = 0; m < 4; ++m) {
+                const int row = row0 + ai * 128 + m * 16; const size_t off = (size_t)row * 2048 + col0; float ss = 0.f;
+#pragma unroll
+                for (int bj = 0; bj < 2; ++bj) {
+                    f32x4 b0, b1; unpack8(bw[ai][m][bj], b0, b1);
+                    const f32x4 o0 = b0 + acc[ai][bj][m][0], o1 = b1 + acc[ai][bj][m][1];
+                    if (outF) { *(f32x4*)(outF + off + bj * 128) = o0; *(f32x4*)(outF + off + bj * 128 + 4) = o1; }
+                    else { *(u32x4*)(Hb + off + bj * 128) = pack8(o0, o1);
+                        ss += (o0[0] * o0[0] + o0[1] * o0[1]) + (o0[2] * o0[2] + o0[3] * o0[3]) + (o1[0] * o1[0] + o1[1] * o1[1]) + (o1[2] * o1[2] + o1[3] * o1[3]); }
+                }
+                if (!outF) { ss += __shfl_xor(ss, 16); ss += __shfl_xor(ss, 32); if (fq == 0) atomicAdd(SS + row, ss); }
+            }
+        }
+    }
+};
+struct EpiRelu2 { static constexpr bool PERM = true, HAS_MID = false; bf16_t* Hd; const float* SS;
     __device__ __forceinline__ void operator()(const AccT& acc, const Unit& u, int wr, int wc, int fr, int fq) const {
         const int row0 = u.pm * 256 + wr * 64 + fr, col0 = u.pn * 256 + wc * 32 + 8 * fq;
+        float rsv[2][4];
 #pragma unroll
         for (int ai = 0; ai < 2; ++ai)
 #pragma unroll
-            for (int m = 0; m < 4; ++m)
+            for (int m = 0; m < 4; ++m) rsv[ai][m] = SS[row0 + ai * 128 + m * 16];
+#pragma unroll
+        for (int ai = 0; ai < 2; ++ai)
+#pragma unroll
+            for (int m = 0; m < 4; ++m) {
+                const float rs = rstd_of(rsv[ai][m]);
 #pragma unroll
                 for (int bj = 0; bj < 2; ++bj) {
-                    f32x4 v0 = acc[ai][bj][m][0], v1 = acc[ai][bj][m][1];
+                    f32x4 v0 = acc[ai][bj][m][0] * rs, v1 = acc[ai][bj][m][1] * rs;
 #pragma unroll
                     for (int j = 0; j < 4; ++j) { const float a = fmaxf(v0[j], 0.f), b = fmaxf(v1[j], 0.f); v0[j] = a * a; v1[j] = b * b; }
                     *(u32x4*)(Hd + (size_t)(row0 + ai * 128 + m * 16) * DFF + col0 + bj * 128) = pack8(v0, v1);
                 }
-    }
-};
-
-__device__ __forceinline__ void transpose_tile(LAS float* tile, const float* src, size_t sld, bf16_t* dst, size_t dld, const int tid) {
-#pragma unroll
-    for (int p = 0; p < 2; ++p) { const int i = (tid >> 4) + 32 * p, j4 = (tid & 15) * 4; const f32x4 v = *(const f32x4*)(src + (size_t)i * sld + j4);
-        tile[i * 65 + j4] = v[0]; tile[i * 65 + j4 + 1] = v[1]; tile[i * 65 + j4 + 2] = v[2]; tile[i * 65 + j4 + 3] = v[3]; }
-    __syncthreads();
-    { const int j = tid >> 3, i8 = (tid & 7) * 8; f32x4 a, b;
-#pragma unroll
-      for (int q = 0; q < 4; ++q) { a[q] = tile[(i8 + q) * 65 + j]; b[q] = tile[(i8 + 4 + q) * 65 + j]; }
-      *(u32x4*)(dst + (size_t)j * dld + i8) = pack8(a, b); }
-    __syncthreads();
-}
+            }
+    }
+};
+
+struct TrTask { const float* src; size_t sld; bf16_t* dst; size_t dld; const float* gk; };
 __device__ __forceinline__ int winT_row(int n0) {
     if (n0 < 512) return n0; if (n0 < 1024) return 1536 + (n0 - 512); if (n0 < 1536) return 2048 + (n0 - 1024);
     if (n0 < 2560) return 2560 + (n0 - 1536); if (n0 < 3584) return 3584 + (n0 - 2560); if (n0 < 4608) return 512 + (n0 - 3584); return n0;
 }
-__device__ void ph_prep(const Params& p, LAS unsigned char* lds) {
-    LAS float* tile = (LAS float*)lds;
-    const int tid = opaque_tid();
-    for (int t = blockIdx.x; t < 2 * 15360; t += gridDim.x) {
-        const int l = t / 15360; int r = t - l * 15360;
-        unsigned char* wl = p.ws + OFF_W + (size_t)l * SZ_LAYER;
-        bf16_t* WinT = (bf16_t*)wl; bf16_t* W1T = (bf16_t*)(wl + SZ_WIN); bf16_t* W2T = (bf16_t*)(wl + SZ_WIN + SZ_W1); bf16_t* WoT = (bf16_t*)(wl + SZ_WIN + SZ_W1 + SZ_W2); bf16_t* WcT = (bf16_t*)(wl + SZ_WIN + SZ_W1 + SZ_W2 + SZ_WO);
-        if (r < 5376) { const int kt = r / 168, nt = r - kt * 168; transpose_tile(tile, p.in[3] + (size_t)l * 2048 * 10752 + (size_t)kt * 64 * 10752 + nt * 64, 10752, WinT + (size_t)winT_row(nt * 64) * 2048 + kt * 64, 2048, tid); continue; }
-        r -= 5376;
-        if (r < 4096) { const int kt = r >> 7, nt = r & 127; transpose_tile(tile, p.in[17] + (size_t)l * 2048 * 8192 + (size_t)kt * 64 * 8192 + nt * 64, 8192, W1T + (size_t)nt * 64 * 2048 + kt * 64, 2048, tid); continue; }
-        r -= 4096;
-        if (r < 4096) { const int kt = r >> 5, nt = r & 31; transpose_tile(tile, p.in[18] + (size_t)l * 8192 * 2048 + (size_t)kt * 64 * 2048 + nt * 64, 2048, W2T + (size_t)nt * 64 * 8192 + kt * 64, 8192, tid); continue; }
-        r -= 4096;
-        if (r < 1024) { const int kt = r >> 5, nt = r & 31; transpose_tile(tile, p.in[15] + (size_t)l * 2048 * 2048 + (size_t)kt * 64 * 2048 + nt * 64, 2048, WoT + (size_t)nt * 64 * 2048 + kt * 64, 2048, tid); continue; }
-        r -= 1024;
-        if (r < 256) { const int kt = r >> 5, nt = r & 31; transpose_tile(tile, p.in[10] + (size_t)l * 512 * 2048 + (size_t)kt * 64 * 2048 + nt * 64, 2048, WcT + (size_t)nt * 64 * XW + 1024 + kt * 64, XW, tid); continue; }
-        r -= 256;
-        { const int kt = r >> 5, nt = r & 31; transpose_tile(tile, p.in[14] + (size_t)l * 1024 * 2048 + (size_t)kt * 64 * 2048 + nt * 64, 2048, WcT + (size_t)nt * 64 * XW + 1536 + kt * 64, XW, tid); }
-    }
-    LAS float* col = (LAS float*)lds;
-    LAS float* ctab = col + 512;
+__device__ __forceinline__ TrTask tr_decode(const Params& p, int t) {
+    const int l = t / 30720; int r = t - l * 30720;
+    unsigned char* wl = p.ws + OFF_W + (size_t)l * SZ_LAYER;
+    bf16_t* WinT = (bf16_t*)wl; bf16_t* W1T = (bf16_t*)(wl + SZ_WIN); bf16_t* W2T = (bf16_t*)(wl + SZ_WIN + SZ_W1); bf16_t* WoT = (bf16_t*)(wl + SZ_WIN + SZ_W1 + SZ_W2); bf16_t* WcT = (bf16_t*)(wl + SZ_WIN + SZ_W1 + SZ_W2 + SZ_WO);
+    if (r < 10752) { const int kt = r / 336, nt = r - kt * 336; return TrTask{p.in[3] + (size_t)l * 2048 * 10752 + (size_t)kt * 64 * 10752 + nt * 32, 10752, WinT + (size_t)winT_row(nt * 32) * 2048 + kt * 64, 2048, p.in[2] + l * DM + kt * 64}; }
+    r -= 10752;
+    if (r < 8192) { const int kt = r >> 8, nt = r & 255; return TrTask{p.in[17] + (size_t)l * 2048 * 8192 + (size_t)kt * 64 * 8192 + nt * 32, 8192, W1T + (size_t)nt * 32 * 2048 + kt * 64, 2048, p.in[16] + l * DM + kt * 64}; }
+    r -= 8192;
+    if (r < 8192) { const int kt = r >> 6, nt = r & 63; return TrTask{p.in[18] + (size_t)l * 8192 * 2048 + (size_t)kt * 64 * 2048 + nt * 32, 2048, W2T + (size_t)nt * 32 * 8192 + kt * 64, 8192, nullptr}; }
+    r -= 8192;
+    if (r < 2048) { const int kt = r >> 6, nt = r & 63; return TrTask{p.in[15] + (size_t)l * 2048 * 2048 + (size_t)kt * 64 * 2048 + nt * 32, 2048, WoT + (size_t)nt * 32 * 2048 + kt * 64, 2048, nullptr}; }
+    r -= 2048;
+    if (r < 512) { const int kt = r >> 6, nt = r & 63; return TrTask{p.in[10] + (size_t)l * 512 * 2048 + (size_t)kt * 64 * 2048 + nt * 32, 2048, WcT + (size_t)nt * 32 * XW + 1024 + kt * 64, XW, nullptr}; }
+    r -= 512;
+    { const int kt = r >> 6, nt = r & 63; return TrTask{p.in[14] + (size_t)l * 1024 * 2048 + (size_t)kt * 64 * 2048 + nt * 32, 2048, WcT + (size_t)nt * 32 * XW + 1536 + kt * 64, XW, nullptr}; }
+}
+__device__ void ph_prep(const Params& p, LAS unsigned char* lds_in, const int WID) {
+    LAS unsigned char* lds = local_lds(lds_in);
+    const int tid = opaque_tid(WID), lane = tid & 63, wv = __builtin_amdgcn_readfirstlane(tid >> 6);
+    LAS float* tile = (LAS float*)lds + wv * (64 * 33);
+    const int ri = lane >> 3, j4 = (lane & 7) * 4, k8 = (lane & 7) * 8;
+    {
+        int t = blockIdx.x * 8 + wv;
+        TrTask cur = tr_decode(p, t);
+        f32x4 v[8], gA, gB;
+#pragma unroll
+        for (int q = 0; q < 8; ++q) v[q] = *(const f32x4*)(cur.src + (size_t)(q * 8 + ri) * cur.sld + j4);
+        { const float* gp = cur.gk ? cur.gk : p.in[2];
+#pragma unroll
+          for (int q = 0; q < 4; ++q) { gA[q] = gp[q * 8 + ri]; gB[q] = gp[(q + 4) * 8 + ri]; }
+          if (!cur.gk) { gA = (f32x4){1.f, 1.f, 1.f, 1.f}; gB = gA; } }
+        for (; t < 2 * 30720; t += NWAVES_TOTAL) {
+            const int tn = t + NWAVES_TOTAL; const bool more = tn < 2 * 30720;
+            const TrTask nxt = tr_decode(p, more ? tn : t);
+            f32x4 vn[8], hA, hB;
+#pragma unroll
+            for (int q = 0; q < 8; ++q) vn[q] = *(const f32x4*)(nxt.src + (size_t)(q * 8 + ri) * nxt.sld + j4);
+            { const float* gp = nxt.gk ? nxt.gk : p.in[2];
+#pragma unroll
+              for (int q = 0; q < 4; ++q) { hA[q] = gp[q * 8 + ri]; hB[q] = gp[(q + 4) * 8 + ri]; }
+              if (!nxt.gk) { hA = (f32x4){1.f, 1.f, 1.f, 1.f}; hB = hA; } }
+#pragma unroll
+            for (int q = 0; q < 8; ++q) { const int i = q * 8 + ri; const f32x4 x = v[q] * (q < 4 ? gA[q & 3] : gB[q & 3]); tile[i * 33 + j4] = x[0]; tile[i * 33 + j4 + 1] = x[1]; tile[i * 33 + j4 + 2] = x[2]; tile[i * 33 + j4 + 3] = x[3]; }
+            asm volatile("s_waitcnt lgkmcnt(0)" ::: "memory"); __builtin_amdgcn_wave_barrier();
+#pragma unroll
+            for (int q = 0; q < 4; ++q) { const int j = q * 8 + ri; f32x4 a, b;
+#pragma unroll
+                for (int e = 0; e < 4; ++e) { a[e] = tile[(k8 + e) * 33 + j]; b[e] = tile[(k8 + 4 + e) * 33 + j]; }
+                *(u32x4*)(cur.dst + (size_t)j * cur.dld + k8) = pack8(a, b); }
+            asm volatile("s_waitcnt lgkmcnt(0)" ::: "memory"); __builtin_amdgcn_wave_barrier();
+            cur = nxt; gA = hA; gB = hB;
+#pragma unroll
+            for (int q = 0; q < 8; ++q) v[q] = vn[q];
+        }
+    }
+    __syncthreads();
+    LAS float* wt = (LAS float*)lds;
+    LAS float* ctab = wt + 512 * 16;
     LAS float* stab = ctab + 128;
-    __syncthreads();
-    if (tid < 128) { float s, c; sincospif((float)tid / 64.0f, &s, &c); ctab[tid] = c; stab[tid] = s; }
-    for (int t = blockIdx.x; t < 2 * 2048; t += gridDim.x) {
-        const int l = t >> 11, e = t & 2047;
+    if (tid < 128) { float sn, cs; sincospif((float)tid / 64.0f, &sn, &cs); ctab[tid] = cs; stab[tid] = sn; }
+    for (int t = blockIdx.x; t < 2 * 128; t += gridDim.x) {
+        const int l = t >> 7, e0 = (t & 127) * 16;
         __syncthreads();
-        col[tid] = p.in[5][(size_t)l * 512 * 2048 + (size_t)tid * 2048 + e];
+        { const float* srow = p.in[5] + (size_t)l * 512 * 2048 + (size_t)tid * 2048 + e0;
+#pragma unroll
+          for (int q = 0; q < 4; ++q) *(LAS f32x4*)(wt + tid * 16 + q * 4) = *(const f32x4*)(srow + q * 4); }
         __syncthreads();
         bf16_t* WcT = (bf16_t*)(p.ws + OFF_W + (size_t)l * SZ_LAYER + SZ_WIN + SZ_W1 + SZ_W2 + SZ_WO);
-#pragma unroll
+#pragma unroll 1
         for (int q = 0; q < 2; ++q) {
             const int kp = tid + 512 * q, g = kp >> 8, part = (kp >> 7) & 1, c = kp & 127;
-            float s = 0.f;
-            for (int m = 0; m < 128; ++m) { const int idx = (c * m) & 127; const float tw = part ? -stab[idx] : ctab[idx]; s += tw * col[g * 128 + m]; }
-            WcT[(size_t)e * XW + kp] = (bf16_t)(cvt_pk_bf16(s * 0.08838834764831845f, 0.f) & 0xffff);
+            f32x4 s0 = {0.f, 0.f, 0.f, 0.f}, s1 = s0, s2 = s0, s3 = s0;
+            for (int m = 0; m < 128; ++m) {
+                const int idx = (c * m) & 127; const float tw = part ? -stab[idx] : ctab[idx];
+                const LAS float* wr_ = wt + (g * 128 + m) * 16;
+                s0 += tw * *(const LAS f32x4*)wr_; s1 += tw * *(const LAS f32x4*)(wr_ + 4); s2 += tw * *(const LAS f32x4*)(wr_ + 8); s3 += tw * *(const LAS f32x4*)(wr_ + 12);
+            }
+            const float sc = 0.08838834764831845f;
+#pragma unroll
+            for (int e = 0; e < 4; ++e) {
+                WcT[(size_t)(e0 + e) * XW + kp] = (bf16_t)(cvt_pk_bf16(s0[e] * sc, 0.f) & 0xffff);
+                WcT[(size_t)(e0 + 4 + e) * XW + kp] = (bf16_t)(cvt_pk_bf16(s1[e] * sc, 0.f) & 0xffff);
+                WcT[(size_t)(e0 + 8 + e) * XW + kp] = (bf16_t)(cvt_pk_bf16(s2[e] * sc, 0.f) & 0xffff);
+                WcT[(size_t)(e0 + 12 + e) * XW + kp] = (bf16_t)(cvt_pk_bf16(s3[e] * sc, 0.f) & 0xffff);
+            }
         }
     }
     bf16_t* Fm = (bf16_t*)(p.ws + OFF_FM);
@@ -361,50 +500,70 @@
     }
 }
 
-__device__ void ph_rmsnorm(const float* x, const float* g, bf16_t* H) {
-    const int tid = opaque_tid(), lane = tid & 63, gw = blockIdx.x * 8 + __builtin_amdgcn_readfirstlane(tid >> 6);
-    for (int row = gw; row < CH; row += NWAVES_TOTAL) {
-        const float* xr = x + (size_t)row * DM; f32x4 v[8]; float ss = 0.f;
-#pragma unroll
-        for (int i = 0; i < 8; ++i) { v[i] = *(const f32x4*)(xr + (i * 64 + lane) * 4); ss += v[i][0] * v[i][0] + v[i][1] * v[i][1] + v[i][2] * v[i][2] + v[i][3] * v[i][3]; }
-#pragma unroll
-        for (int o = 32; o >= 1; o >>= 1) ss += __shfl_xor(ss, o);
-        const float rstd = rsqrtf(ss * (1.0f / DM) + EPS);
-#pragma unroll
-        for (int i = 0; i < 8; ++i) { const f32x4 gv = *(const f32x4*)(g + (i * 64 + lane) * 4); const f32x4 y = v[i] * rstd * gv;
-            u32x2 w; w.x = cvt_pk_bf16(y[0], y[1]); w.y = cvt_pk_bf16(y[2], y[3]); *(u32x2*)(H + (size_t)row * DM + (i * 64 + lane) * 4) = w; }
-    }
-}
-
-__device__ void ph_conv(const bf16_t* Z, bf16_t* X, const float* dw, const float* db, const float* lng, const float* lnb, int S, LAS unsigned char* lds) {
+__device__ void ph_cvt(const float* __restrict__ x, bf16_t* __restrict__ H, float* __restrict__ SS, const int WID) {
+    const int tid = opaque_tid(WID), lane = tid & 63, gw = blockIdx.x * 8 + __builtin_amdgcn_readfirstlane(tid >> 6);
+    for (int row = gw * 2; row < CH; row += NWAVES_TOTAL * 2) {
+        f32x4 v[2][8]; float ss[2] = {0.f, 0.f};
+#pragma unroll
+        for (int r = 0; r < 2; ++r)
+#pragma unroll
+            for (int i = 0; i < 8; ++i) v[r][i] = *(const f32x4*)(x + (size_t)(row + r) * DM + (i * 64 + lane) * 4);
+#pragma unroll
+        for (int r = 0; r < 2; ++r) {
+#pragma unroll
+            for (int i = 0; i < 8; ++i) ss[r] += v[r][i][0] * v[r][i][0] + v[r][i][1] * v[r][i][1] + v[r][i][2] * v[r][i][2] + v[r][i][3] * v[r][i][3];
+#pragma unroll
+            for (int o = 32; o >= 1; o >>= 1) ss[r] += __shfl_xor(ss[r], o);
+#pragma unroll
+            for (int i = 0; i < 8; ++i) { u32x2 w; w.x = cvt_pk_bf16(v[r][i][0], v[r][i][1]); w.y = cvt_pk_bf16(v[r][i][2], v[r][i][3]); *(u32x2*)(H + (size_t)(row + r) * DM + (i * 64 + lane) * 4) = w; }
+            if (lane == 0) SS[row + r] = ss[r];
+        }
+    }
+}
+__device__ __forceinline__ void zero_rows(float* SS, const int WID) { for (int i = blockIdx.x * NTHREADS + opaque_tid(WID); i < CH; i += NBLOCKS * NTHREADS) SS[i] = 0.f; }
+
+__device__ void ph_conv(const bf16_t* Z, bf16_t* X, const float* dw, const float* db, const float* lng, const float* lnb, int S, LAS unsigned char* lds_in, const int WID) {
+    LAS unsigned char* lds = local_lds(lds_in);
     LAS bf16_t* ut = (LAS bf16_t*)lds;
     LAS float* yt = (LAS float*)(lds + 65536);
-    const int tid = opaque_tid(), lane = tid & 63, wid = __builtin_amdgcn_readfirstlane(tid >> 6);
+    const int tid = opaque_tid(WID), lane = tid & 63, wid = __builtin_amdgcn_readfirstlane(tid >> 6);
     float w[31];
 #pragma unroll
     for (int j = 0; j < 31; ++j) w[j] = dw[j * 512 + tid];
     const float bias = db[tid];
+    const f32x4 lg0 = *(const f32x4*)(lng + lane * 8), lg1 = *(const f32x4*)(lng + lane * 8 + 4), lb0 = *(const f32x4*)(lnb + lane * 8), lb1 = *(const f32x4*)(lnb + lane * 8 + 4);
     for (int tl = blockIdx.x; tl < CH / 32; tl += gridDim.x) {
         const int t0 = tl * 32, ss0 = (t0 / S) * S, se = ss0 + S;
         __syncthreads();
-        for (int idx = tid; idx < 62 * 64; idx += NTHREADS) {
-            const int rr = idx >> 6, c8 = (idx & 63) * 8, tok = t0 - 15 + rr;
-            u32x4 o = {0u, 0u, 0u, 0u};
-            if (tok >= ss0 && tok < se) {
-                const u32x4 aw = *(const u32x4*)(Z + (size_t)tok * ZW + c8), gw = *(const u32x4*)(Z + (size_t)tok * ZW + 512 + c8);
-                f32x4 a0, a1, g0, g1; unpack8(aw, a0, a1); unpack8(gw, g0, g1);
-#pragma unroll
-                for (int j = 0; j < 4; ++j) { a0[j] *= sigmoidf_(g0[j]); a1[j] *= sigmoidf_(g1[j]); }
-                o = pack8(a0, a1);
-            }
-            *(LAS u32x4*)(ut + rr * 512 + c8) = o;
+        {
+            u32x4 aw[8], gw[8];
+#pragma unroll
+            for (int k = 0; k < 8; ++k) {
+                const int idx = min(tid + k * NTHREADS, 62 * 64 - 1), rr = idx >> 6, c8 = (idx & 63) * 8, tok = min(max(t0 - 15 + rr, ss0), se - 1);
+                aw[k] = *(const u32x4*)(Z + (size_t)tok * ZW + c8); gw[k] = *(const u32x4*)(Z + (size_t)tok * ZW + 512 + c8);
+            }
+#pragma unroll
+            for (int k = 0; k < 8; ++k) {
+                const int idx = tid + k * NTHREADS, rr = idx >> 6, c8 = (idx & 63) * 8, tok = t0 - 15 + rr;
+                const float keep = (tok >= ss0 && tok < se) ? 1.0f : 0.0f;
+                f32x4 a0, a1, g0, g1; unpack8(aw[k], a0, a1); unpack8(gw[k], g0, g1);
+#pragma unroll
+                for (int j = 0; j < 4; ++j) { a0[j] *= sigmoidf_(g0[j]) * keep; a1[j] *= sigmoidf_(g1[j]) * keep; }
+                if (idx < 62 * 64) *(LAS u32x4*)(ut + rr * 512 + c8) = pack8(a0, a1);
+            }
         }
         __syncthreads();
-        for (int tt = 0; tt < 32; ++tt) {
-            float a = bias;
-#pragma unroll
-            for (int j = 0; j < 31; ++j) a += w[j] * bf2f(ut[(tt + j) * 512 + tid]);
-            yt[tt * 512 + tid] = a;
+        for (int tt = 0; tt < 32; tt += 4) {
+            float a0 = bias, a1 = bias, a2 = bias, a3 = bias;
+#pragma unroll
+            for (int jj = 0; jj < 34; ++jj) {
+                const float xv = bf2f(ut[(tt + jj) * 512 + tid]);
+                if (jj < 31) a0 += w[jj < 31 ? jj : 0] * xv;
+                if (jj >= 1 && jj < 32) a1 += w[(jj >= 1 && jj < 32) ? jj - 1 : 0] * xv;
+                if (jj >= 2 && jj < 33) a2 += w[(jj >= 2 && jj < 33) ? jj - 2 : 0] * xv;
+                if (jj >= 3) a3 += w[jj >= 3 ? jj - 3 : 0] * xv;
+            }
+            yt[tt * 512 + tid] = a0; yt[(tt + 1) * 512 + tid] = a1; yt[(tt + 2) * 512 + tid] = a2; yt[(tt + 3) * 512 + tid] = a3;
         }
         __syncthreads();
 #pragma unroll
@@ -420,7 +579,6 @@
 #pragma unroll
             for (int o = 32; o >= 1; o >>= 1) qv += __shfl_xor(qv, o);
             const float rstd = rsqrtf(qv * (1.0f / 512.0f) + EPS);
-            const f32x4 lg0 = *(const f32x4*)(lng + lane * 8), lg1 = *(const f32x4*)(lng + lane * 8 + 4), lb0 = *(const f32x4*)(lnb + lane * 8), lb1 = *(const f32x4*)(lnb + lane * 8 + 4);
             f32x4 v0 = d0 * rstd * lg0 + lb0, v1 = d1 * rstd * lg1 + lb1;
 #pragma unroll
             for (int j = 0; j < 4; ++j) { v0[j] *= sigmoidf_(v0[j]); v1[j] *= sigmoidf_(v1[j]); }
@@ -430,98 +588,134 @@
     __syncthreads();
 }
 
-__device__ void ph_qknorm(bf16_t* Z, const float* qg, const float* kg) {
-    const int tid = opaque_tid(), lane = tid & 63, gw = blockIdx.x * 8 + __builtin_amdgcn_readfirstlane(tid >> 6);
-    for (int item = gw; item < 2 * CH; item += NWAVES_TOTAL) {
-        const int tok = item >> 1, isk = item & 1;
-        bf16_t* ptr = Z + (size_t)tok * ZW + ZQ + isk * 1024 + lane * 16;
-        const u32x4 w0 = *(const u32x4*)ptr, w1 = *(const u32x4*)(ptr + 8);
-        f32x4 a0, a1, a2, a3; unpack8(w0, a0, a1); unpack8(w1, a2, a3);
-        float ss = 0.f;
-#pragma unroll
-        for (int j = 0; j < 4; ++j) ss += a0[j] * a0[j] + a1[j] * a1[j] + a2[j] * a2[j] + a3[j] * a3[j];
-        ss += __shfl_xor(ss, 1); ss += __shfl_xor(ss, 2); ss += __shfl_xor(ss, 4);
-        const float rstd = rsqrtf(ss * (1.0f / 128.0f) + EPS) * (isk ? 1.0f : 0.08838834764831845f);
-        const float* gp = (isk ? kg : qg) + (lane & 7) * 16;
-        const f32x4 g0 = *(const f32x4*)gp, g1 = *(const f32x4*)(gp + 4), g2 = *(const f32x4*)(gp + 8), g3 = *(const f32x4*)(gp + 12);
-        *(u32x4*)ptr = pack8(a0 * rstd * g0, a1 * rstd * g1); *(u32x4*)(ptr + 8) = pack8(a2 * rstd * g2, a3 * rstd * g3);
-    }
-}
-
-__device__ void ph_attn(const bf16_t* Z, const bf16_t* TT, bf16_t* X, const float* rpb, int S, int rows, int nb) {
-    const int tid = opaque_tid(), lane = tid & 63, g = lane >> 4, n = lane & 15, gw = blockIdx.x * 8 + __builtin_amdgcn_readfirstlane(tid >> 6);
-    const int total = nb * 8 * rows * 4;
+__device__ void ph_qknorm(bf16_t* Z, const float* qg, const float* kg, const int WID) {
+    const int tid = opaque_tid(WID), lane = tid & 63, gw = blockIdx.x * 8 + __builtin_amdgcn_readfirstlane(tid >> 6);
+    f32x4 qgv[4], kgv[4];
+#pragma unroll
+    for (int e = 0; e < 4; ++e) { qgv[e] = *(const f32x4*)(qg + (lane & 7) * 16 + e * 4); kgv[e] = *(const f32x4*)(kg + (lane & 7) * 16 + e * 4); }
+    for (int it0 = gw * 4; it0 < 2 * CH; it0 += NWAVES_TOTAL * 4) {
+        u32x4 w0[4], w1[4];
+#pragma unroll
+        for (int q = 0; q < 4; ++q) { const int item = it0 + q; const bf16_t* ptr = Z + (size_t)(item >> 1) * ZW + ZQ + (item & 1) * 1024 + lane * 16; w0[q] = *(const u32x4*)ptr; w1[q] = *(const u32x4*)(ptr + 8); }
+#pragma unroll
+        for (int q = 0; q < 4; ++q) {
+            const int item = it0 + q, isk = item & 1;
+            bf16_t* ptr = Z + (size_t)(item >> 1) * ZW + ZQ + isk * 1024 + lane * 16;
+            f32x4 a0, a1, a2, a3; unpack8(w0[q], a0, a1); unpack8(w1[q], a2, a3);
+            float ss = 0.f;
+#pragma unroll
+            for (int j = 0; j < 4; ++j) ss += a0[j] * a0[j] + a1[j] * a1[j] + a2[j] * a2[j] + a3[j] * a3[j];
+            ss += __shfl_xor(ss, 1); ss += __shfl_xor(ss, 2); ss += __shfl_xor(ss, 4);
+            const float rstd = rsqrtf(ss * (1.0f / 128.0f) + EPS) * (isk ? 1.0f : 0.08838834764831845f);
+            const f32x4 g0 = isk ? kgv[0] : qgv[0], g1 = isk ? kgv[1] : qgv[1], g2 = isk ? kgv[2] : qgv[2], g3 = isk ? kgv[3] : qgv[3];
+            *(u32x4*)ptr = pack8(a0 * rstd * g0, a1 * rstd * g1); *(u32x4*)(ptr + 8) = pack8(a2 * rstd * g2, a3 * rstd * g3);
+        }
+    }
+}
+
+template <int SHIFT>
+__device__ __forceinline__ void attn_pair(const bf16_t* Z, const bf16_t* TT, bf16_t* X, const LAS float* rp, int S, int b, int h, int r0, int rsA, int j, int lane, float kbound, float bmax, LAS u32x4* pl) {
+    constexpr int NR = 8 + SHIFT;
+    const int g = lane >> 4, n = lane & 15;
     const int kk0 = (n >> 2) * 8 + (n & 3);
+    const int c0 = (j == 0) ? 0 : (j == 1) ? 8 : (j == 2) ? 24 : 32;
+    const int tokq = b * S + r0 * 64 + j * 16 + n;
+    const int tok0 = b * S + rsA * 64 + c0;
+    const char* qU = (const char*)Z + ((size_t)(b * S + r0 * 64 + j * 16) * ZW + ZQ + h * 128) * 2; const unsigned qL = (unsigned)(n * ZW + g * 8) * 2u;
+    const char* kU = (const char*)Z + ((size_t)tok0 * ZW + ZK + h * 128) * 2; const unsigned kL = (unsigned)(kk0 * ZW + g * 8) * 2u;
+    const char* vU = (const char*)TT + ((size_t)(512 + h * 128) * CH + tok0) * 2; const unsigned vL = (unsigned)(n * CH + g * 8) * 2u;
+    bf16x8 qA[4], qB[4];
+#pragma unroll
+    for (int ks = 0; ks < 4; ++ks) { qA[ks] = *(const bf16x8*)(qU + ks * 64 + qL); qB[ks] = *(const bf16x8*)(qU + (size_t)64 * ZW * 2 + ks * 64 + qL); }
+    bf16x8 kf[2][8];
+#define ATT_LOADK(buf, i) do { const char* _k = kU + (size_t)(i) * 64 * ZW * 2; _Pragma("unroll") for (int ks = 0; ks < 4; ++ks) { kf[buf][ks] = *(const bf16x8*)(_k + ks * 64 + kL); kf[buf][4 + ks] = *(const bf16x8*)(_k + (size_t)4 * ZW * 2 + ks * 64 + kL); } } while (0)
+    ATT_LOADK(0, 0); ATT_LOADK(1, 1);
+    float ssA = 0.f, ssB = 0.f;
+#pragma unroll
+    for (int ks = 0; ks < 4; ++ks) { u32x4 wa, wb; __builtin_memcpy(&wa, &qA[ks], 16); __builtin_memcpy(&wb, &qB[ks], 16); f32x4 a0, a1, b0, b1; unpack8(wa, a0, a1); unpack8(wb, b0, b1);
+#pragma unroll
+        for (int e = 0; e < 4; ++e) { ssA += a0[e] * a0[e] + a1[e] * a1[e]; ssB += b0[e] * b0[e] + b1[e] * b1[e]; } }
+    ssA += __shfl_xor(ssA, 16); ssA += __shfl_xor(ssA, 32); ssB += __shfl_xor(ssB, 16); ssB += __shfl_xor(ssB, 32);
+    const float CA = sqrtf(ssA) * kbound + bmax, CB = sqrtf(ssB) * kbound + bmax;
+    const int c = j * 16 + n, start = min(max(c - 8, 0), 48);
+    float lA = 0.f, lB = 0.f;
+#define ATT_SCORE(QF, CC, DR, PDST, LSUM) do { \
+        f32x4 s0 = {0.f, 0.f, 0.f, 0.f}, s1 = s0; \
+        _Pragma("unroll") for (int ks = 0; ks < 4; ++ks) { s0 = __builtin_amdgcn_mfma_f32_16x16x32_bf16(kf[i % 2][ks], QF[ks], s0, 0, 0, 0); s1 = __builtin_amdgcn_mfma_f32_16x16x32_bf16(kf[i % 2][4 + ks], QF[ks], s1, 0, 0, 0); } \
+        const LAS float* bp = rp + (h * 15 + (DR)) * 31; \
+        _Pragma("unroll") for (int jj = 0; jj < 4; ++jj) { \
+            const int kc0 = c0 + g * 8 + jj, kc1 = kc0 + 4; \
+            const bool v0 = (kc0 >= start) && (kc0 < start + 16), v1 = (kc1 >= start) && (kc1 < start + 16); \
+            const float p0 = v0 ? __expf(s0[jj] + bp[min(max(kc0 - c + 15, 0), 30)] - (CC)) : 0.f; \
+            const float p1 = v1 ? __expf(s1[jj] + bp[min(max(kc1 - c + 15, 0), 30)] - (CC)) : 0.f; \
+            s0[jj] = p0; s1[jj] = p1; LSUM += p0 + p1; } \
+        pl[(PDST) * 64] = pack8(s0, s1); } while (0)
+#pragma unroll
+    for (int i = 0; i < NR; ++i) {
+        if (i < 8) ATT_SCORE(qA, CA, (rsA + i) - r0 + 7, i, lA);
+        __builtin_amdgcn_sched_barrier(0);
+        if (i >= SHIFT && i - SHIFT < 8) ATT_SCORE(qB, CB, (rsA + i) - (r0 + 1) + 7, 8 + i - SHIFT, lB);
+        __builtin_amdgcn_sched_barrier(0);
+        if (i + 2 < NR) ATT_LOADK(i % 2, i + 2);
+        asm volatile("" ::: "memory"); __builtin_amdgcn_sched_barrier(0);
+    }
+#undef ATT_SCORE
+#undef ATT_LOADK
+    bf16x8 vf[2][8];
+#define ATT_LOADV(buf, i) do { const char* _v = vU + (i) * 128; _Pragma("unroll") for (int dt = 0; dt < 8; ++dt) vf[buf][dt] = *(const bf16x8*)(_v + (size_t)dt * 16 * CH * 2 + vL); } while (0)
+    ATT_LOADV(0, 0); ATT_LOADV(1, 1);
+    lA += __shfl_xor(lA, 16); lA += __shfl_xor(lA, 32); lB += __shfl_xor(lB, 16); lB += __shfl_xor(lB, 32);
+    const float invA = 1.0f / lA, invB = 1.0f / lB;
+    f32x4 oA[8], oB[8];
+#pragma unroll
+    for (int dt = 0; dt < 8; ++dt) { oA[dt] = (f32x4){0.f, 0.f, 0.f, 0.f}; oB[dt] = (f32x4){0.f, 0.f, 0.f, 0.f}; }
+#pragma unroll
+    for (int i = 0; i < NR; ++i) {
+        if (i < 8) { const u32x4 pw = pl[i * 64]; bf16x8 pb; __builtin_memcpy(&pb, &pw, 16);
+#pragma unroll
+            for (int dt = 0; dt < 8; ++dt) oA[dt] = __builtin_amdgcn_mfma_f32_16x16x32_bf16(vf[i % 2][dt], pb, oA[dt], 0, 0, 0); }
+        if (i >= SHIFT && i - SHIFT < 8) { const u32x4 pw = pl[(8 + i - SHIFT) * 64]; bf16x8 pb; __builtin_memcpy(&pb, &pw, 16);
+#pragma unroll
+            for (int dt = 0; dt < 8; ++dt) oB[dt] = __builtin_amdgcn_mfma_f32_16x16x32_bf16(vf[i % 2][dt], pb, oB[dt], 0, 0, 0); }
+        __builtin_amdgcn_sched_barrier(0);
+        if (i + 2 < NR) ATT_LOADV(i % 2, i + 2);
+        asm volatile("" ::: "memory"); __builtin_amdgcn_sched_barrier(0);
+    }
+#undef ATT_LOADV
+    bf16_t* op = X + (size_t)tokq * XW + 1536 + h * 128 + g * 4;
+#pragma unroll
+    for (int dt = 0; dt < 8; ++dt) {
+        u32x2 w; w.x = cvt_pk_bf16(oA[dt][0] * invA, oA[dt][1] * invA); w.y = cvt_pk_bf16(oA[dt][2] * invA, oA[dt][3] * invA); *(u32x2*)(op + dt * 16) = w;
+        u32x2 v; v.x = cvt_pk_bf16(oB[dt][0] * invB, oB[dt][1] * invB); v.y = cvt_pk_bf16(oB[dt][2] * invB, oB[dt][3] * invB); *(u32x2*)(op + (size_t)64 * XW + dt * 16) = v;
+    }
+}
+__device__ void ph_attn(const bf16_t* Z, const bf16_t* TT, bf16_t* X, const float* rpb, const float* kg, int S, int rows, int nb, LAS unsigned char* lds_in, const int WID) {
+    LAS unsigned char* lds = local_lds(lds_in);
+    const int tid = opaque_tid(WID), lane = tid & 63;
+    LAS float* rp = (LAS float*)lds;
+    __syncthreads();
+    for (int i = tid; i < 8 * 15 * 31; i += NTHREADS) rp[i] = rpb[i];
+    __syncthreads();
+    float bmax = 0.f;
+    for (int i = lane; i < 8 * 15 * 31; i += 64) bmax = fmaxf(bmax, fabsf(rp[i]));
+    float gmax = fmaxf(fabsf(kg[lane]), fabsf(kg[lane + 64]));
+#pragma unroll
+    for (int o = 32; o >= 1; o >>= 1) { bmax = fmaxf(bmax, __shfl_xor(bmax, o)); gmax = fmaxf(gmax, __shfl_xor(gmax, o)); }
+    const float kbound = gmax * 11.313708499f * 1.01f;
+    const int vblk = (blockIdx.x & 7) * (NBLOCKS / 8) + (blockIdx.x >> 3);
+    const int gw = vblk * 8 + __builtin_amdgcn_readfirstlane(tid >> 6);
+    LAS u32x4* pl = (LAS u32x4*)(lds + 15360) + __builtin_amdgcn_readfirstlane(tid >> 6) * (16 * 64) + lane;
+    const int hrows = rows >> 1, total = nb * 8 * hrows * 4;
     for (int u = gw; u < total; u += NWAVES_TOTAL) {
-        const int j = u & 3, rr = u >> 2, r = rr % rows, bh = rr / rows, h = bh & 7, b = bh >> 3;
-        const int rs = min(max(r - 4, 0), rows - 8);
-        const int c0 = (j == 0) ? 0 : (j == 1) ? 8 : (j == 2) ? 24 : 32;
-        const int tokq = b * S + r * 64 + j * 16 + n;
-        const bf16_t* qp = Z + (size_t)tokq * ZW + ZQ + h * 128 + g * 8;
-        bf16x8 qf[4];
-#pragma unroll
-        for (int ks = 0; ks < 4; ++ks) qf[ks] = *(const bf16x8*)(qp + ks * 32);
-        f32x4 sacc[16];
-#pragma unroll
-        for (int i = 0; i < 8; ++i) {
-            const int tokk = b * S + (rs + i) * 64 + c0;
-            const bf16_t* kp0 = Z + (size_t)(tokk + kk0) * ZW + ZK + h * 128 + g * 8;
-            const bf16_t* kp1 = kp0 + (size_t)4 * ZW;
-            f32x4 s0 = {0.f, 0.f, 0.f, 0.f}, s1 = s0;
-#pragma unroll
-            for (int ks = 0; ks < 4; ++ks) {
-                const bf16x8 a0 = *(const bf16x8*)(kp0 + ks * 32), a1 = *(const bf16x8*)(kp1 + ks * 32);
-                s0 = __builtin_amdgcn_mfma_f32_16x16x32_bf16(a0, qf[ks], s0, 0, 0, 0);
-                s1 = __builtin_amdgcn_mfma_f32_16x16x32_bf16(a1, qf[ks], s1, 0, 0, 0);
-            }
-            sacc[2 * i] = s0; sacc[2 * i + 1] = s1;
-        }
-        const int c = j * 16 + n, start = min(max(c - 8, 0), 48);
-        float mx = -3.0e38f;
-#pragma unroll
-        for (int i = 0; i < 8; ++i) {
-            const float* bp = rpb + (h * 15 + (rs + i - r + 7)) * 31;
-#pragma unroll
-            for (int t = 0; t < 2; ++t)
-#pragma unroll
-                for (int jj = 0; jj < 4; ++jj) {
-                    const int kc = c0 + g * 8 + t * 4 + jj; const bool valid = (kc >= start) && (kc < start + 16);
-                    const int dc = min(max(kc - c + 15, 0), 30);
-                    const float sv = valid ? sacc[2 * i + t][jj] + bp[dc] : -1.0e30f;
-                    sacc[2 * i + t][jj] = sv; mx = fmaxf(mx, sv);
-                }
-        }
-        mx = fmaxf(mx, __shfl_xor(mx, 16)); mx = fmaxf(mx, __shfl_xor(mx, 32));
-        float l = 0.f;
-#pragma unroll
-        for (int i = 0; i < 16; ++i)
-#pragma unroll
-            for (int jj = 0; jj < 4; ++jj) { const float pv = __expf(sacc[i][jj] - mx); sacc[i][jj] = pv; l += pv; }
-        l += __shfl_xor(l, 16); l += __shfl_xor(l, 32);
-        const float inv = 1.0f / l;
-        f32x4 oacc[8];
-#pragma unroll
-        for (int dt = 0; dt < 8; ++dt) oacc[dt] = (f32x4){0.f, 0.f, 0.f, 0.f};
-#pragma unroll
-        for (int i = 0; i < 8; ++i) {
-            const int tokk = b * S + (rs + i) * 64 + c0;
-            const u32x4 pw = pack8(sacc[2 * i], sacc[2 * i + 1]);
-            bf16x8 pb; __builtin_memcpy(&pb, &pw, 16);
-            const bf16_t* vp = TT + (size_t)(512 + h * 128 + n) * CH + tokk + g * 8;
-#pragma unroll
-            for (int dt = 0; dt < 8; ++dt) {
-                const bf16x8 av = *(const bf16x8*)(vp + (size_t)dt * 16 * CH);
-                oacc[dt] = __builtin_amdgcn_mfma_f32_16x16x32_bf16(av, pb, oacc[dt], 0, 0, 0);
-            }
-        }
-        bf16_t* op = X + (size_t)tokq * XW + 1536 + h * 128 + g * 4;
-#pragma unroll
-        for (int dt = 0; dt < 8; ++dt) { u32x2 w; w.x = cvt_pk_bf16(oacc[dt][0] * inv, oacc[dt][1] * inv); w.y = cvt_pk_bf16(oacc[dt][2] * inv, oacc[dt][3] * inv); *(u32x2*)(op + dt * 16) = w; }
-    }
-}
-
-__device__ void ph_combine(const bf16_t* E, bf16_t* X) {
-    const int tid = opaque_tid(), lane = tid & 63, gw = blockIdx.x * 8 + __builtin_amdgcn_readfirstlane(tid >> 6);
+        const int j = u & 3, rr = u >> 2, rpi = rr % hrows, bh = rr / hrows, h = bh & 7, b = bh >> 3;
+        const int r0 = 2 * rpi, rsA = min(max(r0 - 4, 0), rows - 8), rsB = min(max(r0 - 3, 0), rows - 8);
+        if (rsB != rsA) attn_pair<1>(Z, TT, X, rp, S, b, h, r0, rsA, j, lane, kbound, bmax, pl);
+        else attn_pair<0>(Z, TT, X, rp, S, b, h, r0, rsA, j, lane, kbound, bmax, pl);
+    }
+}
+
+__device__ void ph_combine(const bf16_t* E, bf16_t* X, const int WID) {
+    const int tid = opaque_tid(WID), lane = tid & 63, gw = blockIdx.x * 8 + __builtin_amdgcn_readfirstlane(tid >> 6);
     const int gq = lane >> 4, c8 = (lane & 15) * 8;
     for (int item = gw; item < CH; item += NWAVES_TOTAL) {
         const int b = item >> 13, k = item & 8191, m = k & 2047;
@@ -540,43 +734,113 @@
     }
 }
 
-constexpr int N_PHASES = 1 + 2 * NCHUNK * 9;
+
+#define XB_TMO      128
+#define XB_XCNT(j)  (256  + 64 * (j))
+#define XB_XSUB(j)  (1280 + 64 * (j))
+#define XB_XGEN(j)  (2304 + 64 * (j))
+#define XB_TOP      3328
+#define XB_TOPGEN   3392
+#define XCD_BAR_WORDS 3456
+#define XB_SPIN_CAP (1u << 20)
+__device__ __forceinline__ unsigned xb_ld(unsigned* p)              { return __hip_atomic_load(p, __ATOMIC_RELAXED, __HIP_MEMORY_SCOPE_AGENT); }
+__device__ __forceinline__ unsigned xb_add(unsigned* p, unsigned v) { return __hip_atomic_fetch_add(p, v, __ATOMIC_RELAXED, __HIP_MEMORY_SCOPE_AGENT); }
+__device__ __forceinline__ unsigned xb_xcc_id() { return (unsigned)__builtin_amdgcn_s_getreg((3 << 11) | 20) & 0xFu; }
+#define XB_SPIN(cond, bar) do { unsigned _sp = 0; while (cond) { __builtin_amdgcn_s_sleep(1); \
+    if ((++_sp & 255u) == 0u) { if (xb_ld(&(bar)[XB_TMO])) break; if (_sp > XB_SPIN_CAP) { atomicAdd(&(bar)[XB_TMO], 1u); break; } } } } while (0)
+struct XcdBarrier { unsigned* bar; unsigned x; volatile LAS unsigned* st; };
+__device__ __forceinline__ XcdBarrier xcd_barrier_post(unsigned* bar, volatile LAS unsigned* st) {
+    XcdBarrier b; b.bar = bar; b.x = xb_xcc_id(); b.st = st;
+    if (threadIdx.x == 0) (void)xb_add(&bar[XB_XCNT(b.x)], 1u);
+    return b;
+}
+__device__ __forceinline__ void xcd_barrier_complete(unsigned* bar, unsigned x, unsigned& nloc, unsigned& nx) {
+    const unsigned G = gridDim.x * gridDim.y * gridDim.z;
+    unsigned sum, cnt, mine, sp = 0u;
+    for (;;) {
+        sum = 0u; cnt = 0u; mine = 0u;
+#pragma unroll
+        for (unsigned j = 0; j < 16; ++j) { const unsigned c = xb_ld(&bar[XB_XCNT(j)]); sum += c; cnt += (c > 0u) ? 1u : 0u; }
+        mine = xb_ld(&bar[XB_XCNT(x)]);
+        if (sum == G) break;
+        __builtin_amdgcn_s_sleep(1);
+        if ((++sp & 255u) == 0u) { if (xb_ld(&bar[XB_TMO])) break; if (sp > XB_SPIN_CAP) { atomicAdd(&bar[XB_TMO], 1u); break; } }
+    }
+    nloc = mine > 0u ? mine : 1u; nx = cnt > 0u ? cnt : 1u;
+}
+__device__ __forceinline__ void xcd_barrier(const XcdBarrier& b, const int WID) {
+    asm volatile("s_waitcnt vmcnt(0)" ::: "memory");
+    __syncthreads();
+    if (opaque_tid(WID) == 0) {
+        unsigned* bar = b.bar; asm volatile("" : "+s"(bar));
+        __builtin_amdgcn_s_waitcnt(0);
+        unsigned nloc = b.st[0], nx = b.st[1];
+        if (nloc == 0u) { xcd_barrier_complete(bar, b.x, nloc, nx); b.st[0] = nloc; b.st[1] = nx; }
+        const unsigned old = xb_add(&bar[XB_XSUB(b.x)], 1u);
+        const unsigned gen = old / nloc;
+        if (old + 1u == (gen + 1u) * nloc) {
+            __builtin_amdgcn_fence(__ATOMIC_RELEASE, "agent");
+            asm volatile("s_waitcnt vmcnt(0)" ::: "memory");
+            const unsigned og = xb_add(&bar[XB_TOP], 1u);
+            const unsigned tg = og / nx;
+            if (og + 1u == (tg + 1u) * nx) xb_add(&bar[XB_TOPGEN], 1u);
+            else XB_SPIN(xb_ld(&bar[XB_TOPGEN]) == tg, bar);
+            __builtin_amdgcn_fence(__ATOMIC_ACQUIRE, "agent");
+            xb_add(&bar[XB_XGEN(b.x)], 1u);
+            asm volatile("s_waitcnt vmcnt(0)" ::: "memory");
+        } else {
+            XB_SPIN(xb_ld(&bar[XB_XGEN(b.x)]) == gen, bar);
+            __builtin_amdgcn_fence(__ATOMIC_ACQUIRE, "agent");
+            asm volatile("s_waitcnt vmcnt(0)" ::: "memory");
+        }
+    }
+    __syncthreads();
+}
+
+constexpr int STEPS = 15;
+constexpr int N_PHASES = 1 + NCHUNK * STEPS;
 
 __global__ void __launch_bounds__(NTHREADS, 2) fwd_kernel(Params p) {
     extern __shared__ __attribute__((aligned(16))) unsigned char lds_raw[];
     LAS unsigned char* lds = (LAS unsigned char*)lds_raw;
     const int G = gridDim.x, cblk = blockIdx.x;
+    const int WID = __builtin_amdgcn_readfirstlane((int)threadIdx.x >> 6);
+    if (threadIdx.x < 4) ((LAS unsigned*)(lds + LDS_BAR_OFF))[threadIdx.x] = 0u;
+    __syncthreads();
+    const XcdBarrier xbar = xcd_barrier_post((unsigned*)(p.ws + OFF_BAR), (volatile LAS unsigned*)(lds + LDS_BAR_OFF));
     unsigned char* ws = p.ws;
     bf16_t* Fm = (bf16_t*)(ws + OFF_FM); bf16_t* H = (bf16_t*)(ws + OFF_H); bf16_t* Z = (bf16_t*)(ws + OFF_Z); bf16_t* HID = Z;
     bf16_t* TT = (bf16_t*)(ws + OFF_TT); bf16_t* E = (bf16_t*)(ws + OFF_E); bf16_t* X = (bf16_t*)(ws + OFF_X); bf16_t* M = (bf16_t*)(ws + OFF_M);
-    for (int phi = p.ph_lo; phi < p.ph_hi; ++phi) {
-        int ph = phi; asm volatile("" : "+s"(ph));
-        if (ph == 0) { ph_prep(p, lds); }
-        else {
-            const int q = ph - 1, layer = q / (NCHUNK * 9), chunk = (q / 9) % NCHUNK, sub = q % 9;
+    ph_prep(p, lds, WID);
+    asm volatile("" ::: "memory");
+    cg::this_grid().sync();
+    for (int phi = 1; phi < N_PHASES; ++phi) {
+        int ph = phi, cb = cblk, Gv = G; asm volatile("" : "+s"(ph), "+s"(cb), "+s"(Gv));
+        {
+            const int q = ph - 1, chunk = q / STEPS, step = q % STEPS, layer = step >= 8 ? 1 : 0, sub = step == 0 ? 0 : (step - 1) % 7 + 1;
             const int sample = chunk == 2, S = sample ? 8192 : 2048, rows = S / 64, nb = CH / S;
             const unsigned char* wl = ws + OFF_W + (size_t)layer * SZ_LAYER;
             const char* WinT = (const char*)wl; const char* W1T = (const char*)(wl + SZ_WIN); const char* W2T = (const char*)(wl + SZ_WIN + SZ_W1);
             const char* WoT = (const char*)(wl + SZ_WIN + SZ_W1 + SZ_W2); const char* WcT = (const char*)(wl + SZ_WIN + SZ_W1 + SZ_W2 + SZ_WO);
             float* xout = p.out + (size_t)chunk * CH * DM;
             const float* xin = layer == 0 ? (sample ? p.in[1] : p.in[0] + (size_t)chunk * CH * DM) : xout;
+            float* SS1 = (float*)(ws + OFF_SS1); float* SS2 = (float*)(ws + OFF_SS2);
             switch (sub) {
-            case 0: ph_rmsnorm(xin, p.in[2] + layer * DM, H); break;
-            case 1: { SchedB Sc{(const char*)H, WinT, G, cblk}; EpiB Ep{Z, TT, p.in[4] + layer * 6144, sample}; pg8::gemm_phase(lds, 2048, 2048, Sc, Ep); } break;
-            case 2: { SchedDFT Sc{(const char*)Fm, (const char*)TT, G, cblk}; EpiDFT Ep{X, E, sample}; pg8::gemm_phase(lds, 2048, CH, Sc, Ep);
+            case 0: ph_cvt(xin, H, SS1, WID); break;
+            case 1: { zero_rows(SS2, WID); SchedB Sc{(const char*)H, WinT, Gv, cb}; EpiB Ep{Z, TT, p.in[4] + layer * 6144, SS1, sample}; pg8::gemm_phase(lds, 2048, 2048, Sc, Ep, WID); } break;
+            case 2: { SchedDFT Sc{(const char*)Fm, (const char*)TT, Gv, cb}; EpiDFT Ep{X, E, sample}; pg8::gemm_phase(lds, 2048, CH, Sc, Ep, WID);
                       __syncthreads();
-                      ph_conv(Z, X, p.in[6] + layer * 31 * 512, p.in[7] + layer * 512, p.in[8] + layer * 512, p.in[9] + layer * 512, S, lds);
-                      ph_qknorm(Z, p.in[11] + layer * 128, p.in[12] + layer * 128); } break;
-            case 3: ph_attn(Z, TT, X, p.in[13] + layer * 8 * 15 * 31, S, rows, nb); if (sample) ph_combine(E, X); break;
-            case 4: { SchedMrg Sc{(const char*)X, WcT, G, cblk}; EpiMrg Ep{Z, M}; pg8::gemm_phase(lds, XW, XW, Sc, Ep); } break;
-            case 5: { SchedPlain Sc{(const char*)M, WoT, 64, 8, 2048, 2048, 32, G, cblk}; EpiRes Ep{xin, xout}; pg8::gemm_phase(lds, 2048, 2048, Sc, Ep); } break;
-            case 6: ph_rmsnorm(xout, p.in[16] + layer * DM, H); break;
-            case 7: { SchedPlain Sc{(const char*)H, W1T, 64, 32, 2048, 2048, 32, G, cblk}; EpiRelu2 Ep{HID}; pg8::gemm_phase(lds, 2048, 2048, Sc, Ep); } break;
-            case 8: { SchedPlain Sc{(const char*)HID, W2T, 64, 8, 8192, 8192, 128, G, cblk}; EpiRes Ep{xout, xout}; pg8::gemm_phase(lds, 8192, 8192, Sc, Ep); } break;
+                      ph_conv(Z, X, p.in[6] + layer * 31 * 512, p.in[7] + layer * 512, p.in[8] + layer * 512, p.in[9] + layer * 512, S, lds, WID);
+                      ph_qknorm(Z, p.in[11] + layer * 128, p.in[12] + layer * 128, WID); } break;
+            case 3: { int reps = (PROBE_DUP == 3) ? 2 : 1; asm volatile("" : "+s"(reps)); for (int rep = 0; rep < reps; ++rep) { ph_attn(Z, TT, X, p.in[13] + layer * 8 * 15 * 31, p.in[12] + layer * 128, S, rows, nb, lds, WID); if (sample) ph_combine(E, X, WID); asm volatile("" ::: "memory"); } } break;
+            case 4: { SchedPlain Sc{(const char*)X, WcT, 64, 8, XW, XW, 40, Gv, cb}; EpiMrg2 Ep{Z, M}; pg8::gemm_phase(lds, XW, XW, Sc, Ep, WID); } break;
+            case 5: { zero_rows(SS1, WID); SchedPlain Sc{(const char*)M, WoT, 64, 8, 2048, 2048, 32, Gv, cb}; EpiRes Ep{H, (float*)nullptr, SS2}; pg8::gemm_phase(lds, 2048, 2048, Sc, Ep, WID); } break;
+            case 6: { SchedPlain Sc{(const char*)H, W1T, 64, 32, 2048, 2048, 32, Gv, cb}; EpiRelu2 Ep{HID, SS2}; pg8::gemm_phase(lds, 2048, 2048, Sc, Ep, WID); } break;
+            case 7: { SchedPlain Sc{(const char*)HID, W2T, 64, 8, 8192, 8192, 128, Gv, cb}; EpiRes Ep{H, layer == 0 ? (float*)nullptr : xout, SS1}; pg8::gemm_phase(lds, 8192, 8192, Sc, Ep, WID); } break;
             }
         }
         asm volatile("" ::: "memory");
-        if (phi + 1 < p.ph_hi) { cg::this_grid().sync(); }
+        if (phi + 1 < N_PHASES) { xcd_barrier(xbar, WID); for (int e = 0; e < PROBE_SYNCS; ++e) xcd_barrier(xbar, WID); }
     }
 }
 
@@ -591,6 +855,7 @@
         ready = 1;
     }
     if (ready < 0) return;
+    if (hipMemsetAsync((char*)d_ws + OFF_BAR, 0, BAR_BYTES, stream) != hipSuccess) { fprintf(stderr, "kernel_launch: memset failed\n"); return; }
     Params p{};
     for (int i = 0; i < 19; ++i) p.in[i] = (const float*)d_in[i];
     p.out = (float*)d_out; p.ws = (unsigned char*)d_ws;
```

Result: faster. 12.99 ms (-16.0%).
